# Performance work log

Measured on AMD Instinct MI355X. Metric: run time of the kernel, lower is better.

The kernel has to match this reference:

```python
"""Hybrid bidirectional encoder trunk: DEPTH interleaved post-norm (DeepNorm) layers.

Layer i uses token mixer (i mod 2): 0 = chunked gMLP spatial gating, 1 = LongNet-style
dilated sliding-window attention with partial rotary. Every layer is followed by a dense
SwiGLU FFN and a gated per-layer input embedding.

The same parameter arrays are applied to two request groups:
  x_prompt (BATCH, SEQ, D_MODEL), p_prompt (DEPTH, BATCH, SEQ, 256) -> y_prompt (BATCH, SEQ, D_MODEL)
  x_sample (DEC_BATCH, DEC_SEQ, D_MODEL), p_sample (DEPTH, DEC_BATCH, DEC_SEQ, 256) -> y_sample
"""
import jax, jax.numpy as jnp
from jax import lax

D_MODEL = 2048
BATCH = 16
SEQ = 2048
DEPTH = 2
DEC_BATCH = 2
DEC_SEQ = 16384

N_MIXERS = 2
N_A_LAYERS = (DEPTH + 1) // 2
N_B_LAYERS = DEPTH // 2
CHUNK = 128
GMLP_WIDTH = D_MODEL
GMLP_GROUPS = 16
GMLP_GROUP_DIM = GMLP_WIDTH // GMLP_GROUPS
HEAD_DIM = 128
HEADS_PER_GROUP = 8
DILATION_PAIRS = ((128, 1), (512, 4), (2048, 16))
N_DIL_GROUPS = len(DILATION_PAIRS)
ATTN_WIDTH = HEADS_PER_GROUP * HEAD_DIM
ROT_DIM = HEAD_DIM // 4
ROPE_THETA = 500000.0
NEG_BIG = -1e30
D_FF = ((8 * D_MODEL + 3 * 256 - 1) // (3 * 256)) * 256
PLE_DIM = 256
DEEPNORM_ALPHA = (2.0 * DEPTH) ** 0.25
DEEPNORM_BETA = (8.0 * DEPTH) ** -0.25
LN_EPS = 1e-5


def layer_norm(x, g, b):
    xf = x.astype(jnp.float32)
    mu = jnp.mean(xf, axis=-1, keepdims=True)
    var = jnp.mean(jnp.square(xf - mu), axis=-1, keepdims=True)
    y = (xf - mu) * lax.rsqrt(var + LN_EPS)
    return (y * g.astype(jnp.float32) + b.astype(jnp.float32)).astype(x.dtype)


def rotary_partial(t, pos):
    half = ROT_DIM // 2
    inv_freq = ROPE_THETA ** (-jnp.arange(0, ROT_DIM, 2, dtype=jnp.float32) / ROT_DIM)
    ang = pos.astype(jnp.float32)[:, None] * inv_freq[None, :]
    cos = jnp.cos(ang)[None, :, None, :]
    sin = jnp.sin(ang)[None, :, None, :]
    tr = t[..., :ROT_DIM].astype(jnp.float32)
    t1, t2 = tr[..., :half], tr[..., half:]
    rot = jnp.concatenate([t1 * cos - t2 * sin, t1 * sin + t2 * cos], axis=-1)
    return jnp.concatenate([rot.astype(t.dtype), t[..., ROT_DIM:]], axis=-1)


def banded_attention(q, k, v, half):
    """Bidirectional banded attention |i - j| <= half on sequences of length L.
    q, k, v: (Bp, L, H, Dh). Returns normalised output (Bp, L, H, Dh) and lse (Bp, L, H)."""
    bp, L, H, dh = q.shape
    blk = 2 * half
    nb = -(-L // blk)
    lp = nb * blk
    qp = jnp.pad(q, ((0, 0), (0, lp - L), (0, 0), (0, 0))).reshape(bp, nb, blk, H, dh)
    pad_k = ((0, 0), (half, lp - L + half), (0, 0), (0, 0))
    kp = jnp.pad(k, pad_k).reshape(bp, nb + 1, blk, H, dh)
    vp = jnp.pad(v, pad_k).reshape(bp, nb + 1, blk, H, dh)
    kwin = jnp.concatenate([kp[:, :-1], kp[:, 1:]], axis=2)
    vwin = jnp.concatenate([vp[:, :-1], vp[:, 1:]], axis=2)
    s = jnp.einsum('bnqhd,bnkhd->bnhqk', qp.astype(jnp.float32), kwin.astype(jnp.float32))
    a = jnp.arange(blk)[:, None]
    c = jnp.arange(2 * blk)[None, :]
    rel = c - a
    band = (rel >= 0) & (rel <= 2 * half)
    j = jnp.arange(nb)[:, None, None] * blk + c[None] - half
    mask = band[None] & (j >= 0) & (j < L)
    s = jnp.where(mask[None, :, None], s, NEG_BIG)
    m = jnp.max(s, axis=-1, keepdims=True)
    p = jnp.exp(s - m)
    den = jnp.sum(p, axis=-1)
    o = jnp.einsum('bnhqk,bnkhd->bnqhd', p, vwin.astype(jnp.float32))
    o = o / jnp.transpose(den, (0, 1, 3, 2))[..., None]
    lse = jnp.transpose(m[..., 0] + jnp.log(den), (0, 1, 3, 2))
    o = o.reshape(bp, lp, H, dh)[:, :L]
    lse = lse.reshape(bp, lp, H)[:, :L]
    return o, lse


def dilated_group(q, k, v, dil, half):
    """Keys gathered by stride dil: residue classes p mod dil form subsequences on which
    query p attends p + m*dil for |m| <= half. q, k, v: (B, S, H, Dh)."""
    b, s, h, dh = q.shape
    L = s // dil

    def to_sub(t):
        return jnp.transpose(t.reshape(b, L, dil, h, dh), (0, 2, 1, 3, 4)).reshape(b * dil, L, h, dh)

    o, lse = banded_attention(to_sub(q), to_sub(k), to_sub(v), half)
    o = jnp.transpose(o.reshape(b, dil, L, h, dh), (0, 2, 1, 3, 4)).reshape(b, s, h, dh)
    lse = jnp.transpose(lse.reshape(b, dil, L, h), (0, 2, 1, 3)).reshape(b, s, h)
    return o, lse


def dilated_attention(x, w_qkv, w_o, pos):
    b, s, _ = x.shape
    qkv = (x @ w_qkv).reshape(b, s, N_DIL_GROUPS, 3, HEADS_PER_GROUP, HEAD_DIM)
    outs, lses = [], []
    for g, (window, dil) in enumerate(DILATION_PAIRS):
        q = rotary_partial(qkv[:, :, g, 0], pos) * (HEAD_DIM ** -0.5)
        k = rotary_partial(qkv[:, :, g, 1], pos)
        v = qkv[:, :, g, 2]
        o, lse = dilated_group(q, k, v, dil, window // (2 * dil))
        outs.append(o)
        lses.append(lse)
    wts = jax.nn.softmax(jnp.stack(lses, axis=0), axis=0)
    o = sum(wts[g][..., None] * outs[g] for g in range(N_DIL_GROUPS))
    return o.astype(x.dtype).reshape(b, s, ATTN_WIDTH) @ w_o


def chunked_gmlp(x, w_in, ln_g, ln_b, w_s, b_s, w_o):
    b, s, _ = x.shape
    h = jax.nn.gelu(x @ w_in, approximate=False)
    u, v = jnp.split(h, 2, axis=-1)
    v = layer_norm(v, ln_g, ln_b).reshape(b, s // CHUNK, CHUNK, GMLP_GROUPS, GMLP_GROUP_DIM)
    v = jnp.einsum('gpq,bnqgc->bnpgc', w_s, v) + jnp.transpose(b_s)[:, :, None]
    return (u * v.reshape(b, s, GMLP_WIDTH)) @ w_o


def swiglu(x, w_gu, w_down):
    g, u = jnp.split(x @ w_gu, 2, axis=-1)
    return (jax.nn.silu(g) * u) @ w_down


def trunk(x, p, w_in_a, ln_v_g, ln_v_b, w_s_a, b_s_a, w_o_a, w_qkv_b, w_o_b,
          ln_mix_g, ln_mix_b, w_ffn_gu, w_ffn_down, ln_ffn_g, ln_ffn_b,
          w_ple_gate, w_ple_proj):
    pos = jnp.arange(x.shape[1], dtype=jnp.float32)
    for i in range(DEPTH):
        j = i // N_MIXERS
        if i % N_MIXERS == 0:
            mix = chunked_gmlp(x, w_in_a[j], ln_v_g[j], ln_v_b[j], w_s_a[j], b_s_a[j], w_o_a[j])
        else:
            mix = dilated_attention(x, w_qkv_b[j], w_o_b[j], pos)
        x = layer_norm(DEEPNORM_ALPHA * x + mix, ln_mix_g[i], ln_mix_b[i])
        x = layer_norm(DEEPNORM_ALPHA * x + swiglu(x, w_ffn_gu[i], w_ffn_down[i]), ln_ffn_g[i], ln_ffn_b[i])
        x = x + jax.nn.sigmoid(x @ w_ple_gate[i]) * (p[i] @ w_ple_proj[i])
    return x


def setup_inputs(seed: int = 0) -> dict:
    key = jax.random.key(seed)
    ks = jax.random.split(key, 24)
    f32 = jnp.float32

    def nrm(k, shape, scale):
        return jax.random.normal(k, shape, f32) * scale

    return {
        "x_prompt": nrm(ks[0], (BATCH, SEQ, D_MODEL), 1.0),
        "x_sample": nrm(ks[1], (DEC_BATCH, DEC_SEQ, D_MODEL), 1.0),
        "p_prompt": nrm(ks[2], (DEPTH, BATCH, SEQ, PLE_DIM), 1.0),
        "p_sample": nrm(ks[3], (DEPTH, DEC_BATCH, DEC_SEQ, PLE_DIM), 1.0),
        "w_in_a": nrm(ks[4], (N_A_LAYERS, D_MODEL, 2 * GMLP_WIDTH), D_MODEL ** -0.5),
        "ln_v_g": 1.0 + nrm(ks[5], (N_A_LAYERS, GMLP_WIDTH), 0.02),
        "ln_v_b": nrm(ks[6], (N_A_LAYERS, GMLP_WIDTH), 0.02),
        "w_s_a": nrm(ks[7], (N_A_LAYERS, GMLP_GROUPS, CHUNK, CHUNK), CHUNK ** -0.5),
        "b_s_a": 1.0 + nrm(ks[8], (N_A_LAYERS, GMLP_GROUPS, CHUNK), 0.01),
        "w_o_a": nrm(ks[9], (N_A_LAYERS, GMLP_WIDTH, D_MODEL), DEEPNORM_BETA * GMLP_WIDTH ** -0.5),
        "w_qkv_b": nrm(ks[10], (N_B_LAYERS, D_MODEL, N_DIL_GROUPS * 3 * ATTN_WIDTH), D_MODEL ** -0.5),
        "w_o_b": nrm(ks[11], (N_B_LAYERS, ATTN_WIDTH, D_MODEL), DEEPNORM_BETA * ATTN_WIDTH ** -0.5),
        "ln_mix_g": 1.0 + nrm(ks[12], (DEPTH, D_MODEL), 0.02),
        "ln_mix_b": nrm(ks[13], (DEPTH, D_MODEL), 0.02),
        "w_ffn_gu": nrm(ks[14], (DEPTH, D_MODEL, 2 * D_FF), D_MODEL ** -0.5),
        "w_ffn_down": nrm(ks[15], (DEPTH, D_FF, D_MODEL), DEEPNORM_BETA * D_FF ** -0.5),
        "ln_ffn_g": 1.0 + nrm(ks[16], (DEPTH, D_MODEL), 0.02),
        "ln_ffn_b": nrm(ks[17], (DEPTH, D_MODEL), 0.02),
        "w_ple_gate": nrm(ks[18], (DEPTH, D_MODEL, D_MODEL), D_MODEL ** -0.5),
        "w_ple_proj": nrm(ks[19], (DEPTH, PLE_DIM, D_MODEL), 0.5 * PLE_DIM ** -0.5),
    }


def reference(x_prompt, x_sample, p_prompt, p_sample, w_in_a, ln_v_g, ln_v_b, w_s_a, b_s_a,
              w_o_a, w_qkv_b, w_o_b, ln_mix_g, ln_mix_b, w_ffn_gu, w_ffn_down, ln_ffn_g,
              ln_ffn_b, w_ple_gate, w_ple_proj):
    y_prompt = trunk(x_prompt, p_prompt, w_in_a, ln_v_g, ln_v_b, w_s_a, b_s_a, w_o_a, w_qkv_b,
                     w_o_b, ln_mix_g, ln_mix_b, w_ffn_gu, w_ffn_down, ln_ffn_g, ln_ffn_b,
                     w_ple_gate, w_ple_proj)
    y_sample = trunk(x_sample, p_sample, w_in_a, ln_v_g, ln_v_b, w_s_a, b_s_a, w_o_a, w_qkv_b,
                     w_o_b, ln_mix_g, ln_mix_b, w_ffn_gu, w_ffn_down, ln_ffn_g, ln_ffn_b,
                     w_ple_gate, w_ple_proj)
    return (y_prompt, y_sample)
```

## Files before the change

kernel.hip:

```cpp
#include <hip/hip_runtime.h>
#include <cstdio>
#include <cstdint>
namespace pg8 {
#define PG8_LAS __attribute__((address_space(3)))
typedef unsigned short bf16_t;
typedef short bf16x8 __attribute__((ext_vector_type(8)));
typedef float f32x4 __attribute__((ext_vector_type(4)));
typedef unsigned u32x4 __attribute__((ext_vector_type(4)));
constexpr int BM = 256, BK = 64, HALF = 128, HTB = HALF * BK * 2  , STAGE_BYTES = 8 * HTB, NXCD = 8, WGM = 8;

__host__ __device__ __forceinline__ int lds_byte(int r, int c) { const int st = (r >> 4) * 2 + (c >> 5), rr = r & 15, cc = c & 31, ob = rr * 64 + cc * 2; return st * 1024 + (ob ^ (((ob >> 9) & 1) << 5)); }
__host__ __device__ __forceinline__ void stage_rc(int b, int& R, int& C) { const int st = b / 1024, sb = b % 1024, swz = sb ^ (((sb >> 9) & 1) << 5); R = (st >> 1) * 16 + swz / 64; C = (st & 1) * 32 + (swz % 64) / 2; }
__host__ __device__ __forceinline__ int perm32(int rho) { const int n = rho >> 4, i = rho & 15; return 8 * (i >> 2) + 4 * n + (i & 3); }

struct Unit { int pm, pn; };
struct Gemm { const bf16_t* A; const bf16_t* Bt; int M, N, K; };

struct StaticOrder {
    int nM, nN, nwg, G, c;
    __host__ __device__ void init(int M, int N, int G_, int c_) { nM = M / BM; nN = N / BM; nwg = nM * nN; G = G_; c = c_; }
    __host__ __device__ bool next(int i, Unit& u) const {
        const long L = (long)i * G + c; if (L >= nwg) return false;
        int wgid = (int)L; { const int q = nwg / NXCD, r = nwg % NXCD, xcd = wgid % NXCD, off = wgid / NXCD; wgid = (xcd < r ? xcd * (q + 1) : r * (q + 1) + (xcd - r) * q) + off; }
        const int nig = WGM * nN, gid = wgid / nig, fm = gid * WGM, gsz = (nM - fm) < WGM ? (nM - fm) : WGM;
        u.pm = fm + ((wgid % nig) % gsz); u.pn = (wgid % nig) / gsz; return true;
    }
    __device__ __forceinline__ void a_ready(const Unit&) const {}
    __device__ __forceinline__ void done(const Unit&) const {}
};
__device__ __forceinline__ unsigned cvt_pk_bf16(float lo, float hi) { unsigned r; asm volatile("v_cvt_pk_bf16_f32 %0, %1, %2" : "=v"(r) : "v"(lo), "v"(hi)); return r; }
typedef float f32x2 __attribute__((ext_vector_type(2)));
__device__ __forceinline__ f32x2 gelu_pk(f32x2 v) {
    const f32x2 av = __builtin_elementwise_abs(v), d = av * 0.2316418882f + 1.0f;
    f32x2 t; t.x = __builtin_amdgcn_rcpf(d.x); t.y = __builtin_amdgcn_rcpf(d.y);
    f32x2 q = t * 0.5307027145f + (-0.7265760135f); q = q * t + 0.7107068705f; q = q * t + (-0.142248368f); q = q * t + 0.127414796f; q = q * t;
    const f32x2 s = (v * v) * (-0.72134752044f);
    f32x2 e; e.x = __builtin_amdgcn_exp2f(s.x); e.y = __builtin_amdgcn_exp2f(s.y);
    const f32x2 m = v * (q * e), r = v - m;
    f32x2 o; o.x = v.x < 0.f ? m.x : r.x; o.y = v.y < 0.f ? m.y : r.y; return o;
}

template <int ACT  > struct EpiBf16 {
    static constexpr bool PERM = true, AFTER_DRAIN = false; static_assert(ACT == 0 || ACT == 1, "EpiBf16: ACT is 0 (none) or 1 (gelu_pk)");
    bf16_t* O; int ldc; const float* bias; int split_cols; size_t split_stride; float scale0;
    __device__ __forceinline__ void operator()(const f32x4 (&acc)[2][2][4][2], const Unit& u, int wr, int wc, int fr, int fq) const {
        const int row0 = u.pm * BM + wr * 64 + fr; int colt = u.pn * BM; bf16_t* base = O;
        float sc = 1.f; if (split_cols) { const int t = colt / split_cols; base += (size_t)t * split_stride; colt -= t * split_cols; if (t == 0) sc = scale0; }
        const int col0 = colt + wc * 32 + 8 * fq, bcol0 = u.pn * BM + wc * 32 + 8 * fq;
        f32x4 bv[2][2];
#pragma unroll
        for (int bj = 0; bj < 2; ++bj)
#pragma unroll
            for (int n = 0; n < 2; ++n) bv[bj][n] = bias ? *(const f32x4*)(bias + bcol0 + bj * HALF + 4 * n) : (f32x4){0.f, 0.f, 0.f, 0.f};
#pragma unroll
        for (int ai = 0; ai < 2; ++ai)
#pragma unroll
            for (int m = 0; m < 4; ++m) { bf16_t* rowp = base + (size_t)(row0 + ai * HALF + m * 16) * ldc + col0;
#pragma unroll
                for (int bj = 0; bj < 2; ++bj) { f32x4 v0 = acc[ai][bj][m][0] + bv[bj][0], v1 = acc[ai][bj][m][1] + bv[bj][1];
                    if (ACT == 1) { f32x2 a = gelu_pk((f32x2){v0[0], v0[1]}), b = gelu_pk((f32x2){v0[2], v0[3]}), c = gelu_pk((f32x2){v1[0], v1[1]}), d = gelu_pk((f32x2){v1[2], v1[3]});
                        v0 = (f32x4){a.x, a.y, b.x, b.y}; v1 = (f32x4){c.x, c.y, d.x, d.y}; }
                    v0 = v0 * sc; v1 = v1 * sc; u32x4 w; w.x = cvt_pk_bf16(v0[0], v0[1]); w.y = cvt_pk_bf16(v0[2], v0[3]); w.z = cvt_pk_bf16(v1[0], v1[1]); w.w = cvt_pk_bf16(v1[2], v1[3]);
                    *(u32x4*)(rowp + bj * HALF) = w; } }
    }
};
}

constexpr int D = 2048, FF = 5632, NGU = 2 * FF, NQKV = 9216, AW = 1024, PLE = 256, HW = 4096;
constexpr int MG = 32768;
constexpr float LN_EPS = 1e-5f;
constexpr float ALPHA = 1.4142135623730951f;
constexpr float QSCALE = 0.08838834764831845f * 1.4426950408889634f;
constexpr float LN2 = 0.6931471805599453f;
constexpr int NWAVES = 8;

constexpr size_t MiB = 1u << 20;
constexpr size_t WS_CTL = 0, CTL_ZERO_BYTES = 65536;
constexpr size_t WS_ROT = 2 * MiB;
constexpr size_t WS_ST1 = 4 * MiB, WS_ST2 = 6 * MiB;
constexpr size_t WS_PART = 8 * MiB;
constexpr size_t WS_VEC = 16 * MiB;
constexpr size_t WS_W_IN = 17 * MiB, WS_W_OA = 33 * MiB, WS_W_S = 41 * MiB, WS_W_QKV = 42 * MiB, WS_W_OB = 78 * MiB;
constexpr size_t WS_W_GU = 82 * MiB, W_GU_STRIDE = 44 * MiB, WS_W_DN = 170 * MiB, W_DN_STRIDE = 22 * MiB;
constexpr size_t WS_W_GT = 214 * MiB, W_GT_STRIDE = 8 * MiB, WS_W_PJ = 230 * MiB, W_PJ_STRIDE = 1 * MiB;
constexpr size_t WS_XB = 232 * MiB;
constexpr size_t WS_BIG = 360 * MiB;
constexpr size_t BIG_H = 0, BIG_GATED = 256 * MiB, BIG_PB = 384 * MiB, BIG_XB2 = 384 * MiB, BIG_HB = 0, BIG_PP = 512 * MiB;
constexpr size_t BIG_QKV = 0, BIG_ATT = 576 * MiB, BIG_LSE = 640 * MiB;
constexpr size_t WS_END = WS_BIG + 643 * MiB;
constexpr int KB32 = 32;
constexpr size_t PART_GU = 0, PART_GU_L = (size_t)2 * KB32 * NGU, PART_GT = 2 * PART_GU_L, PART_GT_L = (size_t)2 * KB32 * D;
constexpr size_t VEC_GU = 0, VEC_GU_L = 2 * NGU, VEC_GT = 2 * VEC_GU_L, VEC_GT_L = 2 * D;
static_assert((PART_GT + 2 * PART_GT_L) * 4 <= 8 * MiB && (VEC_GT + 2 * VEC_GT_L) * 4 <= 1 * MiB, "partials");

constexpr int RING_BYTES = 131072;
constexpr int MISC_OFF = RING_BYTES + 320;
constexpr int STAB_OFF = RING_BYTES + 512;
constexpr int PTAB_OFF = STAB_OFF + 2048;
constexpr int LDS_BYTES = 147456;
static_assert(PTAB_OFF + 8192 <= LDS_BYTES, "LDS map");

#define GAS __attribute__((address_space(1)))
#define LAS __attribute__((address_space(3)))
typedef unsigned short bf16;
typedef unsigned v4u __attribute__((ext_vector_type(4)));
typedef unsigned v2u __attribute__((ext_vector_type(2)));
typedef float f32x4 __attribute__((ext_vector_type(4)));
typedef float f32x2v __attribute__((ext_vector_type(2)));
typedef short bf16x8 __attribute__((ext_vector_type(8)));
typedef short s16x4 __attribute__((ext_vector_type(4)));
#define LDS_WAIT() asm volatile("s_waitcnt lgkmcnt(0)" ::: "memory")
#define VM_WAIT() asm volatile("s_waitcnt vmcnt(0)" ::: "memory")
#define WG_BAR() do { asm volatile("s_waitcnt lgkmcnt(0)" ::: "memory"); __builtin_amdgcn_s_barrier(); asm volatile("" ::: "memory"); } while (0)

__device__ __forceinline__ unsigned f2bf(float f) { unsigned u = __builtin_bit_cast(unsigned, f); return (u + 0x7fffu + ((u >> 16) & 1u)) >> 16; }
__device__ __forceinline__ float bf_round(float f) { return __builtin_bit_cast(float, f2bf(f) << 16); }
__device__ __forceinline__ unsigned pk2(float lo, float hi) { return pg8::cvt_pk_bf16(lo, hi); }
__device__ __forceinline__ float bf_lo(unsigned w) { return __builtin_bit_cast(float, w << 16); }
__device__ __forceinline__ float bf_hi(unsigned w) { return __builtin_bit_cast(float, w & 0xffff0000u); }
__device__ __forceinline__ int opaque_tid() { int t = threadIdx.x; asm volatile("" : "+v"(t)); return t; }
__device__ __forceinline__ float wave_sum(float v) {
#pragma unroll
    for (int o = 1; o < 64; o <<= 1) v += __shfl_xor(v, o);
    return v;
}
__device__ __forceinline__ float fast_exp2(float x) { return __builtin_amdgcn_exp2f(x); }
__device__ __forceinline__ float fast_rcp(float x) { return __builtin_amdgcn_rcpf(x); }
__device__ __forceinline__ float sigmoidf_(float x) { return fast_rcp(1.0f + fast_exp2(-1.4426950408889634f * x)); }
__device__ __forceinline__ unsigned off_b(unsigned row, unsigned ch) { return 256u * row + 16u * (ch ^ (((row & 3u) << 2) | ((row >> 2) & 3u))); }
typedef short v4i16_t __attribute__((ext_vector_type(4)));
__device__ __forceinline__ s16x4 tr_read(LAS const unsigned char* p) { return __builtin_bit_cast(s16x4, __builtin_amdgcn_ds_read_tr16_b64_v4i16((LAS v4i16_t*)p)); }

namespace pg8 {
__device__ __forceinline__ void stab_from_partials(const float* st, int pm, PG8_LAS unsigned char* xl, float eps) {
    const int tid = opaque_tid();
    if (tid < 256) {
        const f32x4* p = (const f32x4*)(st + ((size_t)(pm * BM + tid)) * 16);
        const f32x4 a = p[0], b = p[1], c = p[2], d = p[3];
        const float S = ((a[0] + a[2]) + (b[0] + b[2])) + ((c[0] + c[2]) + (d[0] + d[2]));
        const float Q = ((a[1] + a[3]) + (b[1] + b[3])) + ((c[1] + c[3]) + (d[1] + d[3]));
        const float mean = S * (1.0f / 2048.0f); float var = Q * (1.0f / 2048.0f) - mean * mean; var = var < 0.f ? 0.f : var;
        ((PG8_LAS f32x2*)(xl + (STAB_OFF - RING_BYTES)))[tid] = (f32x2){mean, 1.0f / sqrtf(var + eps)};
    }
    asm volatile("s_waitcnt lgkmcnt(0)" ::: "memory"); __builtin_amdgcn_s_barrier(); asm volatile("" ::: "memory");
}
__device__ __forceinline__ void partials_to_st(float* st, const Unit& u, PG8_LAS unsigned char* xl) {
    asm volatile("s_waitcnt lgkmcnt(0)" ::: "memory"); __builtin_amdgcn_s_barrier(); asm volatile("" ::: "memory");
    const int tid = opaque_tid();
    if (tid < 256) {
        const PG8_LAS f32x4* P = (const PG8_LAS f32x4*)(xl + (PTAB_OFF - RING_BYTES)) + tid * 2;
        const f32x4 a = P[0], b = P[1];
        f32x2 o; o.x = (a[0] + a[2]) + (b[0] + b[2]); o.y = (a[1] + a[3]) + (b[1] + b[3]);
        *(f32x2*)(st + ((size_t)(u.pm * BM + tid) * 8 + u.pn) * 2) = o;
    }
}
struct LaneId { int wr, wc, fr, fq; };
__device__ __forceinline__ LaneId lane_id() { int t = threadIdx.x; asm volatile("" : "+v"(t)); const int wid = __builtin_amdgcn_readfirstlane(t >> 6), lane = t & 63; LaneId L; L.wr = wid >> 2; L.wc = wid & 3; L.fr = lane & 15; L.fq = lane >> 4; return L; }
#define PG8_ROWSUM(s, q, v) do { s += ((v)[0] + (v)[1]) + ((v)[2] + (v)[3]); q += ((v)[0] * (v)[0] + (v)[1] * (v)[1]) + ((v)[2] * (v)[2] + (v)[3] * (v)[3]); } while (0)

template <int ACT> struct EpiPlain {
    static constexpr bool PERM = true, AFTER_DRAIN = false;
    bf16_t* O; int ldc;
    __device__ __forceinline__ void operator()(const f32x4 (&acc)[2][2][4][2], const Unit& u, int, int, int, int) const {
        const LaneId L_ = lane_id(); const int wr = L_.wr, wc = L_.wc, fr = L_.fr, fq = L_.fq;
        const int row0 = u.pm * BM + wr * 64 + fr, col0 = u.pn * BM + wc * 32 + 8 * fq;
#pragma unroll
        for (int ai = 0; ai < 2; ++ai)
#pragma unroll
            for (int m = 0; m < 4; ++m) { bf16_t* rowp = O + (size_t)(row0 + ai * HALF + m * 16) * ldc + col0;
#pragma unroll
                for (int bj = 0; bj < 2; ++bj) { f32x4 v0 = acc[ai][bj][m][0], v1 = acc[ai][bj][m][1];
                    if (ACT == 1) { f32x2 a = gelu_pk((f32x2){v0[0], v0[1]}), b = gelu_pk((f32x2){v0[2], v0[3]}), c = gelu_pk((f32x2){v1[0], v1[1]}), d = gelu_pk((f32x2){v1[2], v1[3]});
                        v0 = (f32x4){a.x, a.y, b.x, b.y}; v1 = (f32x4){c.x, c.y, d.x, d.y}; }
                    u32x4 w; w.x = cvt_pk_bf16(v0[0], v0[1]); w.y = cvt_pk_bf16(v0[2], v0[3]); w.z = cvt_pk_bf16(v1[0], v1[1]); w.w = cvt_pk_bf16(v1[2], v1[3]);
                    *(u32x4*)(rowp + bj * HALF) = w; } }
    }
};
struct EpiQKV {
    static constexpr bool PERM = true, AFTER_DRAIN = false;
    bf16_t* O; const float* rot; int seq_mask; float qscale;
    __device__ __forceinline__ void operator()(const f32x4 (&acc)[2][2][4][2], const Unit& u, int, int, int, int) const {
        const LaneId L_ = lane_id(); const int wr = L_.wr, wc = L_.wc, fr = L_.fr, fq = L_.fq;
        const int colt = u.pn * BM, tsel = (colt % 3072) / 1024;
        const float sc = tsel == 0 ? qscale : 1.0f;
        const bool dorot = (tsel < 2) && (wc == 0);
        const int row0 = u.pm * BM + wr * 64 + fr, col0 = colt + wc * 32 + 8 * fq;
        const float sgn = fq < 2 ? -1.0f : 1.0f;
#pragma unroll
        for (int ai = 0; ai < 2; ++ai)
#pragma unroll
            for (int m = 0; m < 4; ++m) {
                const int row = row0 + ai * HALF + m * 16;
                f32x4 cs[2], sn[2];
                if (dorot) { const float* rp = rot + (size_t)(row & seq_mask) * 32 + 8 * (fq & 1);
                    cs[0] = *(const f32x4*)(rp); cs[1] = *(const f32x4*)(rp + 4); sn[0] = *(const f32x4*)(rp + 16); sn[1] = *(const f32x4*)(rp + 20); }
#pragma unroll
                for (int bj = 0; bj < 2; ++bj) {
                    f32x4 v[2] = {acc[ai][bj][m][0], acc[ai][bj][m][1]};
                    if (dorot) {
#pragma unroll
                        for (int n = 0; n < 2; ++n) { f32x4 pr;
#pragma unroll
                            for (int j = 0; j < 4; ++j) pr[j] = __shfl_xor(v[n][j], 32);
                            v[n] = v[n] * cs[n] + (pr * sn[n]) * sgn; }
                    }
                    v[0] = v[0] * sc; v[1] = v[1] * sc;
                    u32x4 w; w.x = cvt_pk_bf16(v[0][0], v[0][1]); w.y = cvt_pk_bf16(v[0][2], v[0][3]); w.z = cvt_pk_bf16(v[1][0], v[1][1]); w.w = cvt_pk_bf16(v[1][2], v[1][3]);
                    *(u32x4*)(O + (size_t)row * NQKV + col0 + bj * HALF) = w;
                }
            }
    }
};
struct EpiY1 {
    static constexpr bool PERM = true, AFTER_DRAIN = false;
    const float* xin; float* yout; bf16_t* yb; float* st; PG8_LAS unsigned char* xl; float alpha;
    __device__ __forceinline__ void operator()(const f32x4 (&acc)[2][2][4][2], const Unit& u, int, int, int, int) const {
        const LaneId L_ = lane_id(); const int wr = L_.wr, wc = L_.wc, fr = L_.fr, fq = L_.fq;
        const int row0 = u.pm * BM + wr * 64 + fr, col0 = u.pn * BM + wc * 32 + 8 * fq;
        PG8_LAS f32x2* P = (PG8_LAS f32x2*)(xl + (PTAB_OFF - RING_BYTES));
#pragma unroll
        for (int ai = 0; ai < 2; ++ai)
#pragma unroll
            for (int m = 0; m < 4; ++m) {
                const int rl = ai * HALF + wr * 64 + m * 16 + fr; const size_t off = (size_t)(row0 + ai * HALF + m * 16) * D + col0;
                float s = 0.f, q = 0.f;
#pragma unroll
                for (int bj = 0; bj < 2; ++bj) {
                    const f32x4 x0 = *(const f32x4*)(xin + off + bj * HALF), x1 = *(const f32x4*)(xin + off + bj * HALF + 4);
                    const f32x4 y0 = x0 * alpha + acc[ai][bj][m][0], y1 = x1 * alpha + acc[ai][bj][m][1];
                    *(f32x4*)(yout + off + bj * HALF) = y0; *(f32x4*)(yout + off + bj * HALF + 4) = y1;
                    u32x4 w; w.x = cvt_pk_bf16(y0[0], y0[1]); w.y = cvt_pk_bf16(y0[2], y0[3]); w.z = cvt_pk_bf16(y1[0], y1[1]); w.w = cvt_pk_bf16(y1[2], y1[3]);
                    *(u32x4*)(yb + off + bj * HALF) = w;
                    PG8_ROWSUM(s, q, y0); PG8_ROWSUM(s, q, y1);
                }
                s += __shfl_xor(s, 16); q += __shfl_xor(q, 16); s += __shfl_xor(s, 32); q += __shfl_xor(q, 32);
                if (fq == 0) P[rl * 4 + wc] = (f32x2){s, q};
                asm volatile("" ::: "memory");
            }
        partials_to_st(st, u, xl);
    }
};
struct EpiGU {
    static constexpr bool PERM = true, AFTER_DRAIN = false;
    const float* st; const float* cs; const float* bw; bf16_t* H; PG8_LAS unsigned char* xl; float eps;
    __device__ __forceinline__ void operator()(const f32x4 (&acc)[2][2][4][2], const Unit& u, int, int, int, int) const {
        const LaneId L_ = lane_id(); const int wr = L_.wr, wc = L_.wc, fr = L_.fr, fq = L_.fq;
        stab_from_partials(st, u.pm, xl, eps);
        const PG8_LAS f32x2* S = (const PG8_LAS f32x2*)(xl + (STAB_OFF - RING_BYTES));
        const int row0 = u.pm * BM + wr * 64 + fr, col0 = u.pn * BM + wc * 32 + 8 * fq, hcol0 = u.pn * HALF + wc * 32 + 8 * fq;
        f32x4 csv[2][2], bwv[2][2];
#pragma unroll
        for (int bj = 0; bj < 2; ++bj)
#pragma unroll
            for (int n = 0; n < 2; ++n) { csv[bj][n] = *(const f32x4*)(cs + col0 + bj * HALF + 4 * n); bwv[bj][n] = *(const f32x4*)(bw + col0 + bj * HALF + 4 * n); }
#pragma unroll
        for (int ai = 0; ai < 2; ++ai)
#pragma unroll
            for (int m = 0; m < 4; ++m) {
                const int rl = ai * HALF + wr * 64 + m * 16 + fr; const f32x2 sr = S[rl];
                f32x4 h[2];
#pragma unroll
                for (int n = 0; n < 2; ++n) {
                    const f32x4 g = (acc[ai][0][m][n] - csv[0][n] * sr.x) * sr.y + bwv[0][n];
                    const f32x4 uu = (acc[ai][1][m][n] - csv[1][n] * sr.x) * sr.y + bwv[1][n];
#pragma unroll
                    for (int j = 0; j < 4; ++j) h[n][j] = g[j] * __builtin_amdgcn_rcpf(1.0f + __builtin_amdgcn_exp2f(-1.4426950408889634f * g[j])) * uu[j];
                }
                u32x4 w; w.x = cvt_pk_bf16(h[0][0], h[0][1]); w.y = cvt_pk_bf16(h[0][2], h[0][3]); w.z = cvt_pk_bf16(h[1][0], h[1][1]); w.w = cvt_pk_bf16(h[1][2], h[1][3]);
                *(u32x4*)(H + (size_t)(row0 + ai * HALF + m * 16) * FF + hcol0) = w;
            }
    }
};
struct EpiY2 {
    static constexpr bool PERM = true, AFTER_DRAIN = false;
    float* y; bf16_t* yb; const float* st1; float* st2; const float* lng; const float* lnb; PG8_LAS unsigned char* xl; float alpha, eps;
    __device__ __forceinline__ void operator()(const f32x4 (&acc)[2][2][4][2], const Unit& u, int, int, int, int) const {
        const LaneId L_ = lane_id(); const int wr = L_.wr, wc = L_.wc, fr = L_.fr, fq = L_.fq;
        stab_from_partials(st1, u.pm, xl, eps);
        const PG8_LAS f32x2* S = (const PG8_LAS f32x2*)(xl + (STAB_OFF - RING_BYTES));
        PG8_LAS f32x2* P = (PG8_LAS f32x2*)(xl + (PTAB_OFF - RING_BYTES));
        const int row0 = u.pm * BM + wr * 64 + fr, col0 = u.pn * BM + wc * 32 + 8 * fq;
        f32x4 gv[2][2], bv[2][2];
#pragma unroll
        for (int bj = 0; bj < 2; ++bj)
#pragma unroll
            for (int n = 0; n < 2; ++n) { gv[bj][n] = *(const f32x4*)(lng + col0 + bj * HALF + 4 * n); bv[bj][n] = *(const f32x4*)(lnb + col0 + bj * HALF + 4 * n); }
#pragma unroll
        for (int ai = 0; ai < 2; ++ai)
#pragma unroll
            for (int m = 0; m < 4; ++m) {
                const int rl = ai * HALF + wr * 64 + m * 16 + fr; const size_t off = (size_t)(row0 + ai * HALF + m * 16) * D + col0; const f32x2 sr = S[rl];
                float s = 0.f, q = 0.f;
#pragma unroll
                for (int bj = 0; bj < 2; ++bj) {
                    const f32x4 a0 = *(const f32x4*)(y + off + bj * HALF), a1 = *(const f32x4*)(y + off + bj * HALF + 4);
                    const f32x4 x0 = ((a0 - sr.x) * sr.y) * gv[bj][0] + bv[bj][0], x1 = ((a1 - sr.x) * sr.y) * gv[bj][1] + bv[bj][1];
                    const f32x4 y0 = x0 * alpha + acc[ai][bj][m][0], y1 = x1 * alpha + acc[ai][bj][m][1];
                    *(f32x4*)(y + off + bj * HALF) = y0; *(f32x4*)(y + off + bj * HALF + 4) = y1;
                    u32x4 w; w.x = cvt_pk_bf16(y0[0], y0[1]); w.y = cvt_pk_bf16(y0[2], y0[3]); w.z = cvt_pk_bf16(y1[0], y1[1]); w.w = cvt_pk_bf16(y1[2], y1[3]);
                    *(u32x4*)(yb + off + bj * HALF) = w;
                    PG8_ROWSUM(s, q, y0); PG8_ROWSUM(s, q, y1);
                }
                s += __shfl_xor(s, 16); q += __shfl_xor(q, 16); s += __shfl_xor(s, 32); q += __shfl_xor(q, 32);
                if (fq == 0) P[rl * 4 + wc] = (f32x2){s, q};
                asm volatile("" ::: "memory");
            }
        partials_to_st(st2, u, xl);
    }
};
struct EpiPLE {
    static constexpr bool PERM = true, AFTER_DRAIN = false;
    float* y; bf16_t* xb; const bf16_t* pp; const float* st2; const float* lng; const float* lnb; const float* cs; const float* bw; PG8_LAS unsigned char* xl; float eps;
    __device__ __forceinline__ void operator()(const f32x4 (&acc)[2][2][4][2], const Unit& u, int, int, int, int) const {
        const LaneId L_ = lane_id(); const int wr = L_.wr, wc = L_.wc, fr = L_.fr, fq = L_.fq;
        stab_from_partials(st2, u.pm, xl, eps);
        const PG8_LAS f32x2* S = (const PG8_LAS f32x2*)(xl + (STAB_OFF - RING_BYTES));
        const int row0 = u.pm * BM + wr * 64 + fr, col0 = u.pn * BM + wc * 32 + 8 * fq;
#pragma unroll
        for (int bj = 0; bj < 2; ++bj) {
            f32x4 gv[2], bv[2], csv[2], bwv[2];
#pragma unroll
            for (int n = 0; n < 2; ++n) { const int c = col0 + bj * HALF + 4 * n; gv[n] = *(const f32x4*)(lng + c); bv[n] = *(const f32x4*)(lnb + c); csv[n] = *(const f32x4*)(cs + c); bwv[n] = *(const f32x4*)(bw + c); }
#pragma unroll
            for (int ai = 0; ai < 2; ++ai)
#pragma unroll
                for (int m = 0; m < 4; ++m) {
                    const int rl = ai * HALF + wr * 64 + m * 16 + fr; const size_t off = (size_t)(row0 + ai * HALF + m * 16) * D + col0 + bj * HALF; const f32x2 sr = S[rl];
                    const f32x4 a0 = *(const f32x4*)(y + off), a1 = *(const f32x4*)(y + off + 4);
                    const u32x4 pw = *(const u32x4*)(pp + off);
                    f32x4 p0, p1; p0[0] = bf_lo(pw.x); p0[1] = bf_hi(pw.x); p0[2] = bf_lo(pw.y); p0[3] = bf_hi(pw.y); p1[0] = bf_lo(pw.z); p1[1] = bf_hi(pw.z); p1[2] = bf_lo(pw.w); p1[3] = bf_hi(pw.w);
                    const f32x4 x0 = ((a0 - sr.x) * sr.y) * gv[0] + bv[0], x1 = ((a1 - sr.x) * sr.y) * gv[1] + bv[1];
                    const f32x4 t0 = (acc[ai][bj][m][0] - csv[0] * sr.x) * sr.y + bwv[0], t1 = (acc[ai][bj][m][1] - csv[1] * sr.x) * sr.y + bwv[1];
                    f32x4 o0, o1;
#pragma unroll
                    for (int j = 0; j < 4; ++j) { o0[j] = x0[j] + sigmoidf_(t0[j]) * p0[j]; o1[j] = x1[j] + sigmoidf_(t1[j]) * p1[j]; }
                    *(f32x4*)(y + off) = o0; *(f32x4*)(y + off + 4) = o1;
                    if (xb) { u32x4 w; w.x = cvt_pk_bf16(o0[0], o0[1]); w.y = cvt_pk_bf16(o0[2], o0[3]); w.z = cvt_pk_bf16(o1[0], o1[1]); w.w = cvt_pk_bf16(o1[2], o1[3]); *(u32x4*)(xb + off) = w; }
                    asm volatile("" ::: "memory");
                }
        }
    }
};
}
namespace pg8 {
template <class Epi, class Sched, bool ALIGN_EPI = false, bool SP2 = false>
__device__ __forceinline__ void gemm_phase(PG8_LAS unsigned char* lds, const Gemm g, const Sched& S, const Epi& E) {
    int tid_ = threadIdx.x; asm volatile("" : "+v"(tid_)); const int tid = tid_, wid = __builtin_amdgcn_readfirstlane(tid >> 6), lane = tid & 63, wr = wid >> 2, wc = wid & 3, fr = lane & 15, fq = lane >> 4;
    const int K = g.K, nt = K / BK;
    unsigned voffA[2], voffB[2];
#pragma unroll
    for (int i = 0; i < 2; ++i) { int R, C; stage_rc(tid * 16 + i * 8192, R, C); const int Rb = Epi::PERM ? ((R & ~31) + perm32(R & 31)) : R;
        voffA[i] = (unsigned)(R * K + C) * 2u; voffB[i] = (unsigned)(Rb * K + C) * 2u; }
    const size_t kstep = (size_t)(BK * 2);
    const size_t hstep = (size_t)HALF * K * 2;
    const size_t tstep = 2 * hstep;
    const unsigned ldsw = (unsigned)wid * 1024u;
    const int aoff = lds_byte(wr * 64 + fr, fq * 8), boff = lds_byte(wc * 32 + fr, fq * 8);
#define PG8_SA(b, h) (((b) * 2 + (h)) * HTB)
#define PG8_SB(b, h) ((4 + (b) * 2 + (h)) * HTB)
#define PG8_STAGE(bufoff, gbase, voff) do { _Pragma("unroll") for (int _i = 0; _i < 2; ++_i) \
        __builtin_amdgcn_global_load_lds((const unsigned*)((const char*)(gbase) + (voff)[_i]), (PG8_LAS unsigned*)(lds + (bufoff) + ldsw + _i * 8192), 16, 0, 0); } while (0)
#define PG8_LDA(dst, b, h) do { _Pragma("unroll") for (int m = 0; m < 4; ++m) _Pragma("unroll") for (int k = 0; k < 2; ++k) dst[m][k] = *(const PG8_LAS bf16x8*)(lds + PG8_SA(b, h) + aoff + m * 2048 + k * 1024); } while (0)
#define PG8_LDB(dst, b, h) do { _Pragma("unroll") for (int n = 0; n < 2; ++n) _Pragma("unroll") for (int k = 0; k < 2; ++k) dst[n][k] = *(const PG8_LAS bf16x8*)(lds + PG8_SB(b, h) + boff + n * 2048 + k * 1024); } while (0)
#define PG8_MMA(ai, bj, At, Bt) do { __builtin_amdgcn_s_setprio(1); _Pragma("unroll") for (int m = 0; m < 4; ++m) _Pragma("unroll") for (int n = 0; n < 2; ++n) _Pragma("unroll") for (int k = 0; k < 2; ++k) \
        acc[ai][bj][m][n] = __builtin_amdgcn_mfma_f32_16x16x32_bf16(Bt[n][k], At[m][k], acc[ai][bj][m][n], 0, 0, 0); __builtin_amdgcn_s_setprio(0); } while (0)
#define PG8_WAIT_V(n) asm volatile("s_waitcnt vmcnt(" #n ")" ::: "memory")
#define PG8_WAIT_L(n) asm volatile("s_waitcnt lgkmcnt(" #n ")" ::: "memory")
#define PG8_BAR __builtin_amdgcn_s_barrier()
#define PG8_SCHED __builtin_amdgcn_sched_barrier(0)
    Unit cur, nxt; int ui = 0;
    if (!S.next(0, cur)) return;
    f32x4 acc[2][2][4][2];
#pragma unroll
    for (int a = 0; a < 2; ++a)
#pragma unroll
        for (int b = 0; b < 2; ++b)
#pragma unroll
            for (int m = 0; m < 4; ++m)
#pragma unroll
                for (int n = 0; n < 2; ++n) acc[a][b][m][n] = (f32x4){0.f, 0.f, 0.f, 0.f};
    bf16x8 At[4][2], B0[2][2], B1[2][2];
    const char* cA = (const char*)g.A + (size_t)cur.pm * tstep; const char* cB = (const char*)g.Bt + (size_t)cur.pn * tstep;
    S.a_ready(cur);
    if constexpr (SP2) {
        PG8_STAGE(PG8_SB(0, 0), cB, voffB); PG8_STAGE(PG8_SB(0, 1), cB + hstep, voffB); PG8_STAGE(PG8_SA(0, 0), cA, voffA); PG8_STAGE(PG8_SA(0, 1), cA + hstep, voffA);
        if (wr == 1) PG8_BAR;
        PG8_WAIT_V(2); PG8_BAR;
        PG8_STAGE(PG8_SB(1, 0), cB + kstep, voffB); PG8_STAGE(PG8_SA(1, 0), cA + kstep, voffA); PG8_STAGE(PG8_SB(1, 1), cB + hstep + kstep, voffB);
        PG8_WAIT_V(6); PG8_BAR;
    } else {
        PG8_STAGE(PG8_SB(0, 0), cB, voffB); PG8_STAGE(PG8_SA(0, 0), cA, voffA); PG8_STAGE(PG8_SB(0, 1), cB + hstep, voffB); PG8_STAGE(PG8_SA(0, 1), cA + hstep, voffA);
        if (wr == 1) PG8_BAR;
        PG8_WAIT_V(4); PG8_BAR;
        PG8_STAGE(PG8_SB(1, 0), cB + kstep, voffB); PG8_STAGE(PG8_SA(1, 0), cA + kstep, voffA); PG8_STAGE(PG8_SB(1, 1), cB + hstep + kstep, voffB);
        PG8_WAIT_V(6); PG8_BAR;
    }
    for (;;) {
        const bool has_next = S.next(ui + 1, nxt);
        const char* nA = has_next ? (const char*)g.A + (size_t)nxt.pm * tstep : cA; const char* nB = has_next ? (const char*)g.Bt + (size_t)nxt.pn * tstep : cB;
        for (int t = 0; t < nt; t += 2) {
            const bool last = (t == nt - 2);
            const char* a1 = cA + (size_t)(t + 1) * kstep;
            const char* a2 = last ? nA : cA + (size_t)(t + 2) * kstep; const char* b2 = last ? nB : cB + (size_t)(t + 2) * kstep;
            const char* a3 = a2 + kstep; const char* b3 = b2 + kstep;
            if (last && has_next) S.a_ready(nxt);
            if constexpr (SP2) {
            PG8_LDB(B0, 0, 0); PG8_LDB(B1, 0, 1); PG8_SCHED; PG8_LDA(At, 0, 0); PG8_STAGE(PG8_SA(1, 1), a1 + hstep, voffA);
            PG8_WAIT_V(8); PG8_WAIT_L(0); PG8_BAR; PG8_MMA(0, 0, At, B0); PG8_MMA(0, 1, At, B1); PG8_BAR; PG8_SCHED;
            PG8_LDA(At, 0, 1); PG8_STAGE(PG8_SB(0, 0), b2, voffB); PG8_STAGE(PG8_SB(0, 1), b2 + hstep, voffB); PG8_STAGE(PG8_SA(0, 0), a2, voffA);
            PG8_WAIT_V(8); PG8_WAIT_L(0); PG8_BAR; PG8_MMA(1, 0, At, B0); PG8_MMA(1, 1, At, B1); PG8_BAR; PG8_SCHED;
            PG8_LDB(B0, 1, 0); PG8_LDB(B1, 1, 1); PG8_SCHED; PG8_LDA(At, 1, 0); PG8_STAGE(PG8_SA(0, 1), a2 + hstep, voffA);
            PG8_WAIT_V(8); PG8_WAIT_L(0); PG8_BAR; PG8_MMA(0, 0, At, B0); PG8_MMA(0, 1, At, B1); PG8_BAR; PG8_SCHED;
            PG8_LDA(At, 1, 1); PG8_STAGE(PG8_SB(1, 0), b3, voffB); PG8_STAGE(PG8_SB(1, 1), b3 + hstep, voffB); PG8_STAGE(PG8_SA(1, 0), a3, voffA);
            PG8_WAIT_V(8); PG8_WAIT_L(0); PG8_BAR; PG8_MMA(1, 0, At, B0); PG8_MMA(1, 1, At, B1); PG8_BAR; PG8_SCHED;
            } else {
            PG8_LDB(B0, 0, 0); PG8_SCHED; PG8_LDA(At, 0, 0); PG8_STAGE(PG8_SA(1, 1), a1 + hstep, voffA);
            PG8_WAIT_L(8); PG8_BAR; PG8_WAIT_L(0); PG8_MMA(0, 0, At, B0); PG8_BAR; PG8_SCHED;
            PG8_LDB(B1, 0, 1); PG8_STAGE(PG8_SB(0, 0), b2, voffB);
            PG8_BAR; PG8_WAIT_L(0); PG8_MMA(0, 1, At, B1); PG8_BAR;
            PG8_LDA(At, 0, 1); PG8_STAGE(PG8_SA(0, 0), a2, voffA);
            PG8_BAR; PG8_WAIT_L(0); PG8_MMA(1, 0, At, B0); PG8_BAR; PG8_SCHED;
            PG8_STAGE(PG8_SB(0, 1), b2 + hstep, voffB);
            PG8_WAIT_V(6); PG8_BAR; PG8_MMA(1, 1, At, B1); PG8_BAR;
            PG8_LDB(B0, 1, 0); PG8_SCHED; PG8_LDA(At, 1, 0); PG8_STAGE(PG8_SA(0, 1), a2 + hstep, voffA);
            PG8_WAIT_L(8); PG8_BAR; PG8_WAIT_L(0); PG8_MMA(0, 0, At, B0); PG8_BAR; PG8_SCHED;
            PG8_LDB(B1, 1, 1); PG8_STAGE(PG8_SB(1, 0), b3, voffB);
            PG8_BAR; PG8_WAIT_L(0); PG8_MMA(0, 1, At, B1); PG8_BAR;
            PG8_LDA(At, 1, 1); PG8_STAGE(PG8_SA(1, 0), a3, voffA);
            PG8_BAR; PG8_WAIT_L(0); PG8_MMA(1, 0, At, B0); PG8_BAR; PG8_SCHED;
            PG8_STAGE(PG8_SB(1, 1), b3 + hstep, voffB);
            PG8_WAIT_V(6); PG8_BAR; PG8_MMA(1, 1, At, B1); PG8_BAR;
            }
        }
        if constexpr (ALIGN_EPI) { if (wr == 0) PG8_BAR; }
        if constexpr (!Epi::AFTER_DRAIN) { E(acc, cur, wr, wc, fr, fq); S.done(cur); }
        if (!has_next) break;
#pragma unroll
        for (int a = 0; a < 2; ++a)
#pragma unroll
            for (int b = 0; b < 2; ++b)
#pragma unroll
                for (int m = 0; m < 4; ++m)
#pragma unroll
                    for (int n = 0; n < 2; ++n) acc[a][b][m][n] = (f32x4){0.f, 0.f, 0.f, 0.f};
        cur = nxt; cA = nA; cB = nB; ++ui;
        if constexpr (ALIGN_EPI) { if (wr == 1) PG8_BAR; }
    }
    PG8_WAIT_V(0);
    if constexpr (!ALIGN_EPI) { if (wr == 0) PG8_BAR; }
    PG8_BAR;
    if constexpr (Epi::AFTER_DRAIN) { E.fused(acc, cur, wr, wc, fr, fq, lds, wid, lane); S.done(cur); }
#undef PG8_SA
#undef PG8_SB
#undef PG8_STAGE
#undef PG8_LDA
#undef PG8_LDB
#undef PG8_MMA
#undef PG8_WAIT_V
#undef PG8_WAIT_L
#undef PG8_BAR
#undef PG8_SCHED
}
}
#define XB_TMO      128
#define XB_XCNT(j)  (256  + 64 * (j))
#define XB_XSUB(j)  (1280 + 64 * (j))
#define XB_XGEN(j)  (2304 + 64 * (j))
#define XB_TOP      3328
#define XB_TOPGEN   3392
#define XCD_BAR_WORDS 3456
#define XB_SPIN_CAP (1u << 18)

__device__ __forceinline__ unsigned xb_ld(unsigned* p)              { return __hip_atomic_load(p, __ATOMIC_RELAXED, __HIP_MEMORY_SCOPE_AGENT); }
__device__ __forceinline__ unsigned xb_add(unsigned* p, unsigned v) { return __hip_atomic_fetch_add(p, v, __ATOMIC_RELAXED, __HIP_MEMORY_SCOPE_AGENT); }
__device__ __forceinline__ unsigned xb_xcc_id() { return (unsigned)__builtin_amdgcn_s_getreg((3 << 11) | 20) & 0xFu; }
#define XB_SPIN(cond, bar) do { unsigned _sp = 0; while (cond) { __builtin_amdgcn_s_sleep(1); \
    if ((++_sp & 255u) == 0u) { if (xb_ld(&(bar)[XB_TMO])) break; if (_sp > XB_SPIN_CAP) { atomicAdd(&(bar)[XB_TMO], 1u); break; } } } } while (0)

struct XcdBarrier {
    unsigned* bar; unsigned x;
    volatile LAS unsigned* st;
};

__device__ __forceinline__ XcdBarrier xcd_barrier_post(unsigned* bar, volatile LAS unsigned* st) {
    XcdBarrier b; b.bar = bar; b.x = xb_xcc_id(); b.st = st;
    if (threadIdx.x == 0) (void)xb_add(&bar[XB_XCNT(b.x)], 1u);
    return b;
}
__device__ __forceinline__ void xcd_barrier_complete(unsigned* bar, unsigned x, unsigned& nloc, unsigned& nx) {
    const unsigned G = gridDim.x * gridDim.y * gridDim.z;
    unsigned sum, cnt, mine, sp = 0u;
    for (;;) {
        sum = 0u; cnt = 0u; mine = 0u;
#pragma unroll
        for (unsigned j = 0; j < 16; ++j) { const unsigned c = xb_ld(&bar[XB_XCNT(j)]); sum += c; cnt += (c > 0u) ? 1u : 0u; mine = (j == x) ? c : mine; }
        if (sum == G) break;
        __builtin_amdgcn_s_sleep(1);
        if ((++sp & 255u) == 0u) { if (xb_ld(&bar[XB_TMO])) break; if (sp > XB_SPIN_CAP) { atomicAdd(&bar[XB_TMO], 1u); break; } }
    }
    nloc = mine > 0u ? mine : 1u; nx = cnt > 0u ? cnt : 1u;
}

__device__ __forceinline__ void xcd_barrier(const XcdBarrier& b) {
    asm volatile("s_waitcnt vmcnt(0)" ::: "memory");
    __syncthreads();
    if (threadIdx.x == 0) {
        unsigned* bar = b.bar;
        __builtin_amdgcn_s_waitcnt(0);
        unsigned nloc = b.st[0], nx = b.st[1];
        if (nloc == 0u) { xcd_barrier_complete(bar, b.x, nloc, nx); b.st[0] = nloc; b.st[1] = nx; }
        const unsigned old = xb_add(&bar[XB_XSUB(b.x)], 1u);
        const unsigned gen = old / nloc;
        if (old + 1u == (gen + 1u) * nloc) {
            __builtin_amdgcn_fence(__ATOMIC_RELEASE, "agent");
            asm volatile("s_waitcnt vmcnt(0)" ::: "memory");
            const unsigned og = xb_add(&bar[XB_TOP], 1u);
            const unsigned tg = og / nx;
            if (og + 1u == (tg + 1u) * nx) xb_add(&bar[XB_TOPGEN], 1u);
            else XB_SPIN(xb_ld(&bar[XB_TOPGEN]) == tg, bar);
            __builtin_amdgcn_fence(__ATOMIC_ACQUIRE, "agent");
            xb_add(&bar[XB_XGEN(b.x)], 1u);
            asm volatile("s_waitcnt vmcnt(0)" ::: "memory");
        } else {
            XB_SPIN(xb_ld(&bar[XB_XGEN(b.x)]) == gen, bar);
            __builtin_amdgcn_fence(__ATOMIC_ACQUIRE, "agent");
            asm volatile("s_waitcnt vmcnt(0)" ::: "memory");
        }
    }
    __syncthreads();
}

__device__ const float kInvFreq[16] = {1.000000000e+00f, 4.403665960e-01f, 1.939227432e-01f, 8.539710194e-02f, 3.760603070e-02f, 1.656044088e-02f, 7.292664610e-03f, 3.211446106e-03f,
                                       1.414213562e-03f, 6.227724371e-04f, 2.742481884e-04f, 1.207697351e-04f, 5.318295734e-05f, 2.341999971e-05f, 1.031338525e-05f, 4.541670478e-06f};

__device__ __forceinline__ void sincos_f64(float angf, float& so, float& co) {
    const double a = (double)angf;
    const double k = __builtin_rint(a * 0.63661977236758134308);
    const double r = __builtin_fma(-k, 6.123233995736766e-17, __builtin_fma(-k, 1.5707963267948966, a));
    const double r2 = r * r;
    double s = -7.6471637318198164759e-13; s = s * r2 + 1.6059043836821614599e-10; s = s * r2 - 2.5052108385441718775e-8; s = s * r2 + 2.7557319223985890653e-6;
    s = s * r2 - 1.9841269841269841270e-4; s = s * r2 + 8.3333333333333333333e-3; s = s * r2 - 1.6666666666666666667e-1; s = s * r2 * r + r;
    double c = 4.7794773323873852974e-14; c = c * r2 - 1.1470745597729724714e-11; c = c * r2 + 2.0876756987868098979e-9; c = c * r2 - 2.7557319223985890653e-7;
    c = c * r2 + 2.4801587301587301587e-5; c = c * r2 - 1.3888888888888888889e-3; c = c * r2 + 4.1666666666666666667e-2; c = c * r2 - 0.5; c = c * r2 + 1.0;
    const int q = (int)((long long)k & 3);
    const double sv = (q == 0) ? s : (q == 1) ? c : (q == 2) ? -s : -c;
    const double cv = (q == 0) ? c : (q == 1) ? -s : (q == 2) ? -c : s;
    so = (float)sv; co = (float)cv;
}

struct TJob { const float* W; int K, N; bf16* WT; int mode; const float* g; const float* b; float* pcs; float* pbw; };
__device__ __forceinline__ void tr_item(const TJob& J, LAS float* scr, int item, int lane) {
    const int nblk = J.N / 32, kb = item / nblk, nb = item - kb * nblk, k0 = 64 * kb, n0 = 32 * nb;
#pragma unroll 8
    for (int i = 0; i < 32; ++i) { const int kk = 2 * i + (lane >> 5); scr[kk * 33 + (lane & 31)] = J.W[(size_t)(k0 + kk) * J.N + n0 + (lane & 31)]; }
    LDS_WAIT(); asm volatile("" ::: "memory");
    int drow0 = n0;
    if (J.mode == 2) { const int isup = n0 >= FF ? 1 : 0, hc = n0 - isup * FF; drow0 = 256 * (hc >> 7) + 128 * isup + (hc & 127); }
    const int c = lane & 7;
    float gk[8];
#pragma unroll
    for (int j = 0; j < 8; ++j) gk[j] = J.mode ? J.g[k0 + 8 * c + j] : 1.0f;
#pragma unroll
    for (int j = 0; j < 4; ++j) { const int n = (lane >> 3) + 8 * j; const LAS float* s = scr + (8 * c) * 33 + n;
        v4u o; o.x = pk2(s[0 * 33] * gk[0], s[1 * 33] * gk[1]); o.y = pk2(s[2 * 33] * gk[2], s[3 * 33] * gk[3]); o.z = pk2(s[4 * 33] * gk[4], s[5 * 33] * gk[5]); o.w = pk2(s[6 * 33] * gk[6], s[7 * 33] * gk[7]);
        *(GAS v4u*)(J.WT + (size_t)(drow0 + n) * J.K + k0 + 8 * c) = o; }
    if (J.mode) {
        float cs = 0.f, bw = 0.f; const int kh = (lane >> 5) * 32;
#pragma unroll 8
        for (int t = 0; t < 32; ++t) { const int kk = kh + t; const float w = scr[kk * 33 + (lane & 31)]; cs += bf_round(w * J.g[k0 + kk]); bw += w * J.b[k0 + kk]; }
        cs += __shfl_xor(cs, 32); bw += __shfl_xor(bw, 32);
        if (lane < 32) { J.pcs[(size_t)kb * J.N + drow0 + lane] = cs; J.pbw[(size_t)kb * J.N + drow0 + lane] = bw; }
    }
    LDS_WAIT(); asm volatile("" ::: "memory");
}

struct Args { const float* in[20]; float* out; unsigned char* ws; int ph_lo, ph_hi; };
#define CAS __attribute__((address_space(4)))
__device__ __forceinline__ const unsigned char CAS* kargs_() { const unsigned char CAS* p = (const unsigned char CAS*)__builtin_amdgcn_kernarg_segment_ptr(); asm volatile("" : "+s"(p)); return p; }
__device__ __forceinline__ const float* arg_in(int i) { return (const float*)(const GAS float*)*(const float* const CAS*)(kargs_() + 8 * i); }
__device__ __forceinline__ float* arg_out() { return (float*)(GAS float*)*(float* const CAS*)(kargs_() + 160); }
__device__ __forceinline__ unsigned char* arg_ws() { return (unsigned char*)(GAS unsigned char*)*(unsigned char* const CAS*)(kargs_() + 168); }
static_assert(sizeof(Args) == 184, "Args layout");

__device__ __forceinline__ TJob make_job(int id) {
    unsigned char* ws = arg_ws(); float* part = (float*)(ws + WS_PART);
    TJob J; J.mode = 0; J.g = nullptr; J.b = nullptr; J.pcs = nullptr; J.pbw = nullptr;
    switch (id) {
    case 0: J.W = arg_in(4); J.K = D; J.N = HW; J.WT = (bf16*)(ws + WS_W_IN); break;
    case 1: J.W = arg_in(9); J.K = D; J.N = D; J.WT = (bf16*)(ws + WS_W_OA); break;
    case 2: J.W = arg_in(10); J.K = D; J.N = NQKV; J.WT = (bf16*)(ws + WS_W_QKV); break;
    case 3: J.W = arg_in(11); J.K = AW; J.N = D; J.WT = (bf16*)(ws + WS_W_OB); break;
    case 4: case 5: { const int l = id - 4; J.W = arg_in(14) + (size_t)l * D * NGU; J.K = D; J.N = NGU; J.WT = (bf16*)(ws + WS_W_GU + l * W_GU_STRIDE); J.mode = 2;
        J.g = arg_in(12) + l * D; J.b = arg_in(13) + l * D; J.pcs = part + PART_GU + l * PART_GU_L; J.pbw = J.pcs + (size_t)KB32 * NGU; break; }
    case 6: case 7: { const int l = id - 6; J.W = arg_in(15) + (size_t)l * FF * D; J.K = FF; J.N = D; J.WT = (bf16*)(ws + WS_W_DN + l * W_DN_STRIDE); break; }
    case 8: case 9: { const int l = id - 8; J.W = arg_in(18) + (size_t)l * D * D; J.K = D; J.N = D; J.WT = (bf16*)(ws + WS_W_GT + l * W_GT_STRIDE); J.mode = 1;
        J.g = arg_in(16) + l * D; J.b = arg_in(17) + l * D; J.pcs = part + PART_GT + l * PART_GT_L; J.pbw = J.pcs + (size_t)KB32 * D; break; }
    default: { const int l = id - 10; J.W = arg_in(19) + (size_t)l * PLE * D; J.K = PLE; J.N = D; J.WT = (bf16*)(ws + WS_W_PJ + l * W_PJ_STRIDE); break; }
    }
    return J;
}
__device__ __forceinline__ int job_items(int id) {
    switch (id) { case 0: return (D / 64) * (HW / 32); case 1: return (D / 64) * (D / 32); case 2: return (D / 64) * (NQKV / 32); case 3: return (AW / 64) * (D / 32);
        case 4: case 5: return (D / 64) * (NGU / 32); case 6: case 7: return (FF / 64) * (D / 32); case 8: case 9: return (D / 64) * (D / 32); default: return (PLE / 64) * (D / 32); }
}

__device__ __forceinline__ void conv_bf16(const float* src, bf16* dst, size_t n8, size_t gt, size_t nthr) {
    for (size_t i = gt; i < n8; i += nthr) {
        const f32x4 a = *(const GAS f32x4*)(src + 8 * i), b = *(const GAS f32x4*)(src + 8 * i + 4);
        v4u o; o.x = pk2(a[0], a[1]); o.y = pk2(a[2], a[3]); o.z = pk2(b[0], b[1]); o.w = pk2(b[2], b[3]);
        *(GAS v4u*)(dst + 8 * i) = o;
    }
}

__device__ __forceinline__ void prologue_phase(LAS unsigned char* lds, int G) {
    const int tid = opaque_tid(), lane = tid & 63, wave = tid >> 6;
    LAS float* scr = (LAS float*)(lds + wave * 16384);
    const int gw = blockIdx.x * NWAVES + wave, NGW = G * NWAVES;
#pragma unroll 1
    for (int id = 0; id < 12; ++id) {
        const TJob J = make_job(id); const int ni = job_items(id);
#pragma unroll 1
        for (int it = gw; it < ni; it += NGW) tr_item(J, scr, it, lane);
    }
    const size_t gt = (size_t)blockIdx.x * 512 + tid, nthr = (size_t)G * 512;
    conv_bf16(arg_in(7), (bf16*)(arg_ws() + WS_W_S), (size_t)16 * 128 * 128 / 8, gt, nthr);
    float* rot = (float*)(arg_ws() + WS_ROT);
    for (size_t i = gt; i < (size_t)16384 * 16; i += nthr) { const int pos = (int)(i >> 4), f = (int)(i & 15); float s, c; sincos_f64((float)pos * kInvFreq[f], s, c); rot[pos * 32 + f] = c; rot[pos * 32 + 16 + f] = s; }
}
__device__ __forceinline__ void finalize_vecs(int G) {
    const float* part = (const float*)(arg_ws() + WS_PART); float* vec = (float*)(arg_ws() + WS_VEC);
    const int gt = blockIdx.x * 512 + opaque_tid(), nthr = G * 512;
    for (int i = gt; i < 2 * 2 * NGU; i += nthr) {
        const float* p = part + PART_GU + (size_t)(i / NGU) * KB32 * NGU + (i % NGU); float s = 0.f;
        for (int kb = 0; kb < KB32; ++kb) s += p[(size_t)kb * NGU];
        vec[VEC_GU + i] = s;
    }
    for (int i = gt; i < 2 * 2 * D; i += nthr) {
        const float* p = part + PART_GT + (size_t)(i / D) * KB32 * D + (i % D); float s = 0.f;
        for (int kb = 0; kb < KB32; ++kb) s += p[(size_t)kb * D];
        vec[VEC_GT + i] = s;
    }
}

__device__ __forceinline__ void sgu_phase(LAS unsigned char* lds, const bf16* H, bf16* GATED, const bf16* WS, const float* bs, const float* lng, const float* lnb, int G) {
    const int tid = opaque_tid(), lane = tid & 63, wave = tid >> 6, i16 = lane & 15, kq = lane >> 4;
    LAS f32x2v* SV = (LAS f32x2v*)(lds + STAB_OFF);
#pragma unroll 1
    for (int chunk = blockIdx.x; chunk < MG / 128; chunk += G) {
        const size_t row0 = (size_t)chunk * 128;
#pragma unroll 1
        for (int rr = 0; rr < 16; ++rr) {
            const int r = wave * 16 + rr; const bf16* vrow = H + (row0 + r) * HW + D;
            v4u d[4]; float x[32]; float s = 0.f;
#pragma unroll
            for (int j = 0; j < 4; ++j) d[j] = *(const GAS v4u*)(vrow + 8 * (lane + 64 * j));
#pragma unroll
            for (int j = 0; j < 4; ++j) { x[8 * j + 0] = bf_lo(d[j].x); x[8 * j + 1] = bf_hi(d[j].x); x[8 * j + 2] = bf_lo(d[j].y); x[8 * j + 3] = bf_hi(d[j].y);
                x[8 * j + 4] = bf_lo(d[j].z); x[8 * j + 5] = bf_hi(d[j].z); x[8 * j + 6] = bf_lo(d[j].w); x[8 * j + 7] = bf_hi(d[j].w); }
#pragma unroll
            for (int j = 0; j < 32; ++j) s += x[j];
            const float mean = wave_sum(s) * (1.0f / D); float s2 = 0.f;
#pragma unroll
            for (int j = 0; j < 32; ++j) { const float t = x[j] - mean; s2 += t * t; }
            const float rstd = 1.0f / sqrtf(wave_sum(s2) * (1.0f / D) + LN_EPS);
            if (lane == 0) SV[r] = (f32x2v){mean, rstd};
        }
        WG_BAR();
        const int p = 16 * wave + i16;
#pragma unroll 1
        for (int g = 0; g < 16; ++g) {
            LAS unsigned char* img = lds + (g & 1) * 32768;
#pragma unroll
            for (int n = 0; n < 4; ++n) {
                const int id = tid + 512 * n, q = id >> 4, ch = id & 15; const int c0 = g * 128 + ch * 8;
                const v4u d = *(const GAS v4u*)(H + (row0 + q) * HW + D + c0);
                const f32x2v sr = SV[q];
                const f32x4 g0 = *(const GAS f32x4*)(lng + c0), g1 = *(const GAS f32x4*)(lng + c0 + 4), b0 = *(const GAS f32x4*)(lnb + c0), b1 = *(const GAS f32x4*)(lnb + c0 + 4);
                f32x4 x0, x1; x0[0] = bf_lo(d.x); x0[1] = bf_hi(d.x); x0[2] = bf_lo(d.y); x0[3] = bf_hi(d.y); x1[0] = bf_lo(d.z); x1[1] = bf_hi(d.z); x1[2] = bf_lo(d.w); x1[3] = bf_hi(d.w);
                x0 = ((x0 - sr.x) * sr.y) * g0 + b0; x1 = ((x1 - sr.x) * sr.y) * g1 + b1;
                v4u o; o.x = pk2(x0[0], x0[1]); o.y = pk2(x0[2], x0[3]); o.z = pk2(x1[0], x1[1]); o.w = pk2(x1[2], x1[3]);
                *(LAS v4u*)(img + off_b(q, ch)) = o;
            }
            bf16x8 wf[4];
#pragma unroll
            for (int s = 0; s < 4; ++s) wf[s] = *(const GAS bf16x8*)(WS + ((size_t)(g * 128 + p)) * 128 + 32 * s + 8 * kq);
            const float bias = bs[g * 128 + p];
            WG_BAR();
            f32x4 acc[8];
#pragma unroll
            for (int ct = 0; ct < 8; ++ct) {
                f32x4 c4 = (f32x4){0.f, 0.f, 0.f, 0.f};
#pragma unroll
                for (int s = 0; s < 4; ++s) {
                    const unsigned qq = (unsigned)(i16 >> 2), pp = (unsigned)(lane & 3);
                    const s16x4 lo = tr_read(img + off_b(32 * s + 8 * kq + qq, 2 * ct + (pp >> 1)) + 8 * (pp & 1));
                    const s16x4 hi = tr_read(img + off_b(32 * s + 8 * kq + 4 + qq, 2 * ct + (pp >> 1)) + 8 * (pp & 1));
                    const bf16x8 af = __builtin_shufflevector(lo, hi, 0, 1, 2, 3, 4, 5, 6, 7);
                    c4 = __builtin_amdgcn_mfma_f32_16x16x32_bf16(af, wf[s], c4, 0, 0, 0);
                }
                acc[ct] = c4;
            }
#pragma unroll
            for (int ct = 0; ct < 8; ++ct) {
                const int c = g * 128 + 16 * ct + 4 * kq;
                const v2u uw = *(const GAS v2u*)(H + (row0 + p) * HW + c);
                const float o0 = (acc[ct][0] + bias) * bf_lo(uw.x), o1 = (acc[ct][1] + bias) * bf_hi(uw.x), o2 = (acc[ct][2] + bias) * bf_lo(uw.y), o3 = (acc[ct][3] + bias) * bf_hi(uw.y);
                v2u ow; ow.x = pk2(o0, o1); ow.y = pk2(o2, o3);
                *(GAS v2u*)(GATED + (row0 + p) * D + c) = ow;
            }
        }
        WG_BAR();
    }
}

__device__ __forceinline__ void attn_phase(LAS unsigned char* lds, bf16* QKV, float* LSE, int S, int G) {
    const int tid = opaque_tid(), lane = tid & 63, wave = tid >> 6, iq = lane & 15, kq = lane >> 4;
    LAS unsigned char* Kimg = lds; LAS unsigned char* Vimg = lds + 65536;
    const int tps = S >> 7;
#pragma unroll 1
    for (int u = blockIdx.x; u < 3 * 8 * (MG / 128); u += G) {
        const int g = u / (8 * (MG / 128)), rem = u - g * (8 * (MG / 128)), h = rem & 7, ts = rem >> 3;
        const int ldil = 2 * g, dil = 1 << ldil;
        const int b = ts / tps, wslot = ts - b * tps;
        const int L = S >> ldil, tpr = L >> 7;
        const int r = wslot / tpr, it = wslot - r * tpr, i0 = it * 128;
        const size_t tok0 = (size_t)b * S + r;
        bf16* Qb = QKV + g * 3072 + h * 128; const bf16* Kb = Qb + 1024; const bf16* Vb = Qb + 2048;
#pragma unroll
        for (int n = 0; n < 8; ++n) {
            const int id = tid + 512 * n, kl = id >> 4, ch = id & 15, j = i0 - 64 + kl;
            v4u kv = (v4u){0u, 0u, 0u, 0u}, vv = (v4u){0u, 0u, 0u, 0u};
            if (j >= 0 && j < L) { const size_t off = (tok0 + (size_t)j * dil) * NQKV + ch * 8; kv = *(const GAS v4u*)(Kb + off); vv = *(const GAS v4u*)(Vb + off); }
            *(LAS v4u*)(Kimg + off_b(kl, ch)) = kv; *(LAS v4u*)(Vimg + off_b(kl, ch)) = vv;
        }
        const int qi = i0 + 16 * wave + iq; const size_t qtok = tok0 + (size_t)qi * dil;
        bf16x8 qf[4];
#pragma unroll
        for (int s = 0; s < 4; ++s) qf[s] = *(const GAS bf16x8*)(Qb + qtok * NQKV + 32 * s + 8 * kq);
        WG_BAR();
        f32x4 st[9];
#pragma unroll
        for (int T = 0; T < 9; ++T) {
            f32x4 c4 = (f32x4){0.f, 0.f, 0.f, 0.f};
#pragma unroll
            for (int s = 0; s < 4; ++s) { const bf16x8 kf = *(const LAS bf16x8*)(Kimg + off_b(16 * wave + 16 * T + iq, 4 * s + kq)); c4 = __builtin_amdgcn_mfma_f32_16x16x32_bf16(kf, qf[s], c4, 0, 0, 0); }
            st[T] = c4;
        }
        float mx = -3.0e38f;
#pragma unroll
        for (int T = 0; T < 9; ++T)
#pragma unroll
            for (int e = 0; e < 4; ++e) { const int kr = 16 * T + 4 * kq + e - iq, j = i0 + 16 * wave - 64 + 16 * T + 4 * kq + e;
                const bool ok = (kr >= 0) && (kr <= 128) && (j >= 0) && (j < L); st[T][e] = ok ? st[T][e] : -1.0e30f; mx = fmaxf(mx, st[T][e]); }
        mx = fmaxf(mx, __shfl_xor(mx, 16)); mx = fmaxf(mx, __shfl_xor(mx, 32));
        float den = 0.f;
#pragma unroll
        for (int T = 0; T < 9; ++T)
#pragma unroll
            for (int e = 0; e < 4; ++e) { const float pv = fast_exp2(st[T][e] - mx); st[T][e] = pv; den += pv; }
        den += __shfl_xor(den, 16); den += __shfl_xor(den, 32);
        bf16x8 pf[5];
#pragma unroll
        for (int s2 = 0; s2 < 5; ++s2) {
            v4u w; w.x = pk2(st[2 * s2][0], st[2 * s2][1]); w.y = pk2(st[2 * s2][2], st[2 * s2][3]);
            if (s2 < 4) { w.z = pk2(st[2 * s2 + 1][0], st[2 * s2 + 1][1]); w.w = pk2(st[2 * s2 + 1][2], st[2 * s2 + 1][3]); } else { w.z = 0u; w.w = 0u; }
            pf[s2] = __builtin_bit_cast(bf16x8, w);
        }
        const float inv = 1.0f / den;
        const unsigned qq = (unsigned)(iq >> 2), pp = (unsigned)(lane & 3);
#pragma unroll
        for (int c = 0; c < 8; ++c) {
            f32x4 o4 = (f32x4){0.f, 0.f, 0.f, 0.f};
#pragma unroll
            for (int s2 = 0; s2 < 5; ++s2) {
                unsigned r0 = 16 * wave + 32 * s2 + 4 * kq + qq, r1 = r0 + 16; r1 = r1 > 255u ? 255u : r1;
                const s16x4 lo = tr_read(Vimg + off_b(r0, 2 * c + (pp >> 1)) + 8 * (pp & 1));
                const s16x4 hi = tr_read(Vimg + off_b(r1, 2 * c + (pp >> 1)) + 8 * (pp & 1));
                const bf16x8 vf = __builtin_shufflevector(lo, hi, 0, 1, 2, 3, 4, 5, 6, 7);
                o4 = __builtin_amdgcn_mfma_f32_16x16x32_bf16(vf, pf[s2], o4, 0, 0, 0);
            }
            v2u ow; ow.x = pk2(o4[0] * inv, o4[1] * inv); ow.y = pk2(o4[2] * inv, o4[3] * inv);
            *(GAS v2u*)(Qb + qtok * NQKV + 16 * c + 4 * kq) = ow;
        }
        if (kq == 0) LSE[(qtok * 3 + g) * 8 + h] = (mx + __builtin_amdgcn_logf(den)) * LN2;
        WG_BAR();
    }
}
__device__ __forceinline__ void combine_phase(const bf16* QKV, const float* LSE, bf16* ATT, int G) {
    const size_t gt = (size_t)blockIdx.x * 512 + opaque_tid(), nthr = (size_t)G * 512;
    for (size_t i = gt; i < (size_t)MG * 128; i += nthr) {
        const size_t t = i >> 7; const int ch = (int)(i & 127), h = ch >> 4;
        const float l0 = LSE[(t * 3 + 0) * 8 + h], l1 = LSE[(t * 3 + 1) * 8 + h], l2 = LSE[(t * 3 + 2) * 8 + h];
        const float m = fmaxf(l0, fmaxf(l1, l2));
        float w0 = fast_exp2((l0 - m) * 1.4426950408889634f), w1 = fast_exp2((l1 - m) * 1.4426950408889634f), w2 = fast_exp2((l2 - m) * 1.4426950408889634f);
        const float inv = 1.0f / (w0 + w1 + w2); w0 *= inv; w1 *= inv; w2 *= inv;
        const v4u a = *(const GAS v4u*)(QKV + t * NQKV + ch * 8), b = *(const GAS v4u*)(QKV + t * NQKV + 3072 + ch * 8), c = *(const GAS v4u*)(QKV + t * NQKV + 6144 + ch * 8);
        v4u o;
        o.x = pk2(w0 * bf_lo(a.x) + w1 * bf_lo(b.x) + w2 * bf_lo(c.x), w0 * bf_hi(a.x) + w1 * bf_hi(b.x) + w2 * bf_hi(c.x));
        o.y = pk2(w0 * bf_lo(a.y) + w1 * bf_lo(b.y) + w2 * bf_lo(c.y), w0 * bf_hi(a.y) + w1 * bf_hi(b.y) + w2 * bf_hi(c.y));
        o.z = pk2(w0 * bf_lo(a.z) + w1 * bf_lo(b.z) + w2 * bf_lo(c.z), w0 * bf_hi(a.z) + w1 * bf_hi(b.z) + w2 * bf_hi(c.z));
        o.w = pk2(w0 * bf_lo(a.w) + w1 * bf_lo(b.w) + w2 * bf_lo(c.w), w0 * bf_hi(a.w) + w1 * bf_hi(b.w) + w2 * bf_hi(c.w));
        *(GAS v4u*)(ATT + t * AW + ch * 8) = o;
    }
}

#ifndef MK_PER_PHASE
#define MK_PER_PHASE 0
#endif
constexpr int N_PHASES = 1 + 2 * (1 + 2 + 4 + 3 + 4);

__global__ void __launch_bounds__(NWAVES * 64, 2) trunk_fwd(Args args) {
    extern __shared__ __attribute__((aligned(16))) unsigned char lds_raw[];
    LAS unsigned char* lds = (LAS unsigned char*)lds_raw;
    LAS unsigned char* xl = lds + RING_BYTES;
    const int G = gridDim.x;
    for (int u = threadIdx.x; u < (LDS_BYTES - RING_BYTES) / 4; u += NWAVES * 64) ((LAS unsigned*)(lds + RING_BYTES))[u] = 0u;
    __syncthreads();
    const int lo = args.ph_lo, hi = args.ph_hi;
    XcdBarrier bar; bar.bar = (unsigned*)(arg_ws() + WS_CTL); bar.x = 0; bar.st = (volatile LAS unsigned*)(lds + MISC_OFF) + 8;
    if (hi - lo > 1) bar = xcd_barrier_post((unsigned*)(arg_ws() + WS_CTL), (volatile LAS unsigned*)(lds + MISC_OFF) + 8);
    int pc = 0;
#define RUN_PH (pc >= lo && pc < hi)
#define SEAM() do { if (pc >= lo && pc + 1 < hi) { XcdBarrier b2_ = bar; asm volatile("" : "+s"(b2_.bar), "+s"(b2_.x)); b2_.bar = (unsigned*)(GAS unsigned*)b2_.bar; xcd_barrier(b2_); } ++pc; } while (0)
#define WSP(T, off) ((T*)(arg_ws() + (off)))
#define BIGP(T, off) ((T*)(arg_ws() + WS_BIG + (off)))
#define XOUT(grp) (arg_out() + (size_t)(grp) * MG * D)
#define VECP() ((const float*)(arg_ws() + WS_VEC))

    if (RUN_PH) { prologue_phase(lds, G); }
    SEAM();
#pragma unroll 1
    for (int grp = 0; grp < 2; ++grp) {
        const int S = grp == 0 ? 2048 : 16384;
        if (RUN_PH) {
            conv_bf16(arg_in(grp), WSP(bf16, WS_XB), (size_t)MG * D / 8, (size_t)blockIdx.x * 512 + opaque_tid(), (size_t)G * 512);
            if (grp == 0) finalize_vecs(G);
        }
        SEAM();
#pragma unroll 1
        for (int layer = 0; layer < 2; ++layer) {
            if (layer == 0) {
                if (RUN_PH) {
                    pg8::Gemm g{WSP(bf16, WS_XB), WSP(const bf16, WS_W_IN), MG, HW, D}; pg8::StaticOrder So; So.init(MG, HW, G, (int)blockIdx.x);
                    pg8::EpiPlain<1> E{BIGP(bf16, BIG_H), HW};
                    pg8::gemm_phase<pg8::EpiPlain<1>, pg8::StaticOrder, true, true>(lds, g, So, E);
                }
                SEAM();
                if (RUN_PH) { sgu_phase(lds, BIGP(const bf16, BIG_H), BIGP(bf16, BIG_GATED), WSP(const bf16, WS_W_S), arg_in(8), arg_in(5), arg_in(6), G); }
                SEAM();
            } else {
                if (RUN_PH) {
                    pg8::Gemm g{WSP(bf16, WS_XB), WSP(const bf16, WS_W_QKV), MG, NQKV, D}; pg8::StaticOrder So; So.init(MG, NQKV, G, (int)blockIdx.x);
                    pg8::EpiQKV E{BIGP(bf16, BIG_QKV), WSP(const float, WS_ROT), S - 1, QSCALE};
                    pg8::gemm_phase<pg8::EpiQKV, pg8::StaticOrder, true, true>(lds, g, So, E);
                }
                SEAM();
                if (RUN_PH) { attn_phase(lds, BIGP(bf16, BIG_QKV), BIGP(float, BIG_LSE), S, G); }
                SEAM();
                if (RUN_PH) { combine_phase(BIGP(const bf16, BIG_QKV), BIGP(const float, BIG_LSE), BIGP(bf16, BIG_ATT), G); }
                SEAM();
            }
            if (RUN_PH) {
                conv_bf16(arg_in(2 + grp) + (size_t)layer * MG * PLE, BIGP(bf16, BIG_PB), (size_t)MG * PLE / 8, (size_t)blockIdx.x * 512 + opaque_tid(), (size_t)G * 512);
                pg8::Gemm g{layer == 0 ? BIGP(const bf16, BIG_GATED) : BIGP(const bf16, BIG_ATT), layer == 0 ? WSP(const bf16, WS_W_OA) : WSP(const bf16, WS_W_OB), MG, D, layer == 0 ? D : AW};
                pg8::StaticOrder So; So.init(MG, D, G, (int)blockIdx.x);
                pg8::EpiY1 E{layer == 0 ? arg_in(grp) : (const float*)XOUT(grp), XOUT(grp), WSP(bf16, WS_XB), WSP(float, WS_ST1), xl, ALPHA};
                pg8::gemm_phase<pg8::EpiY1, pg8::StaticOrder, true, true>(lds, g, So, E);
            }
            SEAM();
            if (RUN_PH) {
                { pg8::Gemm g{BIGP(const bf16, BIG_PB), WSP(const bf16, WS_W_PJ + layer * W_PJ_STRIDE), MG, D, PLE}; pg8::StaticOrder So; So.init(MG, D, G, (int)blockIdx.x);
                  pg8::EpiPlain<0> E{BIGP(bf16, BIG_PP), D};
                  pg8::gemm_phase<pg8::EpiPlain<0>, pg8::StaticOrder, true, true>(lds, g, So, E); }
                { pg8::Gemm g{WSP(const bf16, WS_XB), WSP(const bf16, WS_W_GU + layer * W_GU_STRIDE), MG, NGU, D}; pg8::StaticOrder So; So.init(MG, NGU, G, (int)blockIdx.x);
                  pg8::EpiGU E{WSP(const float, WS_ST1), VECP() + VEC_GU + layer * VEC_GU_L, VECP() + VEC_GU + layer * VEC_GU_L + NGU, BIGP(bf16, BIG_HB), xl, LN_EPS};
                  pg8::gemm_phase<pg8::EpiGU, pg8::StaticOrder, true, true>(lds, g, So, E); }
            }
            SEAM();
            if (RUN_PH) {
                pg8::Gemm g{BIGP(const bf16, BIG_HB), WSP(const bf16, WS_W_DN + layer * W_DN_STRIDE), MG, D, FF}; pg8::StaticOrder So; So.init(MG, D, G, (int)blockIdx.x);
                pg8::EpiY2 E{XOUT(grp), BIGP(bf16, BIG_XB2), WSP(const float, WS_ST1), WSP(float, WS_ST2), arg_in(12) + layer * D, arg_in(13) + layer * D, xl, ALPHA, LN_EPS};
                pg8::gemm_phase<pg8::EpiY2, pg8::StaticOrder, true, true>(lds, g, So, E);
            }
            SEAM();
            if (RUN_PH) {
                pg8::Gemm g{BIGP(const bf16, BIG_XB2), WSP(const bf16, WS_W_GT + layer * W_GT_STRIDE), MG, D, D}; pg8::StaticOrder So; So.init(MG, D, G, (int)blockIdx.x);
                pg8::EpiPLE E{XOUT(grp), layer == 0 ? WSP(bf16, WS_XB) : (bf16*)nullptr, BIGP(const bf16, BIG_PP), WSP(const float, WS_ST2), arg_in(16) + layer * D, arg_in(17) + layer * D,
                              VECP() + VEC_GT + layer * VEC_GT_L, VECP() + VEC_GT + layer * VEC_GT_L + D, xl, LN_EPS};
                pg8::gemm_phase<pg8::EpiPLE, pg8::StaticOrder, true, true>(lds, g, So, E);
            }
            SEAM();
        }
    }
#undef RUN_PH
#undef SEAM
}

extern "C" void kernel_launch(void* const* d_in, const int* in_sizes, int n_in, void* d_out, int out_size, void* d_ws, size_t ws_size, hipStream_t stream) {
    static int grid = 0;
    if (grid == 0) {
        if (n_in != 20 || in_sizes[0] != MG * D || in_sizes[1] != MG * D || out_size != 2 * MG * D || ws_size < WS_END) {
            fprintf(stderr, "kernel_launch: unexpected shapes (n_in %d, in0 %d, out %d, ws %zu < %zu); nothing launched\n", n_in, n_in > 0 ? in_sizes[0] : -1, out_size, ws_size, (size_t)WS_END); grid = -1; return; }
        int dev = 0, cus = 0, per_cu = 0;
        if (hipGetDevice(&dev) != hipSuccess || hipDeviceGetAttribute(&cus, hipDeviceAttributeMultiprocessorCount, dev) != hipSuccess) { grid = -1; return; }
        if (hipFuncSetAttribute((const void*)trunk_fwd, hipFuncAttributeMaxDynamicSharedMemorySize, LDS_BYTES) != hipSuccess) { fprintf(stderr, "kernel_launch: hipFuncSetAttribute failed\n"); grid = -1; return; }
        if (hipOccupancyMaxActiveBlocksPerMultiprocessor(&per_cu, (const void*)trunk_fwd, NWAVES * 64, LDS_BYTES) != hipSuccess || per_cu < 1)
            fprintf(stderr, "kernel_launch: note: occupancy query reports %d workgroups per CU\n", per_cu);
        (void)hipGetLastError();
        grid = cus;
    }
    if (grid < 0) return;
    if (hipMemsetAsync((char*)d_ws + WS_CTL, 0, CTL_ZERO_BYTES, stream) != hipSuccess) return;
    Args a{};
    for (int i = 0; i < 20; ++i) a.in[i] = (const float*)d_in[i];
    a.out = (float*)d_out; a.ws = (unsigned char*)d_ws;
#if MK_PER_PHASE
    for (int p = 0; p < N_PHASES; ++p) { a.ph_lo = p; a.ph_hi = p + 1; hipLaunchKernelGGL(trunk_fwd, dim3(grid), dim3(NWAVES * 64), LDS_BYTES, stream, a); }
#else
    a.ph_lo = 0; a.ph_hi = N_PHASES;
    hipLaunchKernelGGL(trunk_fwd, dim3(grid), dim3(NWAVES * 64), LDS_BYTES, stream, a);
#endif
    const hipError_t le = hipPeekAtLastError();
    if (le != hipSuccess) fprintf(stderr, "kernel_launch: launch failed: %s\n", hipGetErrorName(le));
}
```

Baseline: 14.64 ms.

## Switch to fp16 storage and MFMA, and drop the fp32 residual stream

Replaces bf16 packing, unpacking and MFMA with fp16 equivalents. The residual path now keeps only a 16-bit copy in epilogues instead of also reading and writing an fp32 residual, which cuts global memory traffic in the Y1, Y2 and PLE epilogues. It also swaps __shfl_xor for explicit ds_bpermute with a lane id passed in, threads a wave id through the GEMM structures, and wraps phases in REPS repeat loops. The risks are fp16 range overflow in activations and accuracy loss from no longer carrying an fp32 residual between layers.

Result: faster. 14.33 ms (-2.1%).

```diff
diff --git a/kernel.hip b/kernel.hip
--- a/kernel.hip
+++ b/kernel.hip
@@ -14,7 +14,7 @@
 __host__ __device__ __forceinline__ int perm32(int rho) { const int n = rho >> 4, i = rho & 15; return 8 * (i >> 2) + 4 * n + (i & 3); }
 
 struct Unit { int pm, pn; };
-struct Gemm { const bf16_t* A; const bf16_t* Bt; int M, N, K; };
+struct Gemm { const bf16_t* A; const bf16_t* Bt; int M, N, K, wid0; };
 
 struct StaticOrder {
     int nM, nN, nwg, G, c;
@@ -28,7 +28,11 @@
     __device__ __forceinline__ void a_ready(const Unit&) const {}
     __device__ __forceinline__ void done(const Unit&) const {}
 };
-__device__ __forceinline__ unsigned cvt_pk_bf16(float lo, float hi) { unsigned r; asm volatile("v_cvt_pk_bf16_f32 %0, %1, %2" : "=v"(r) : "v"(lo), "v"(hi)); return r; }
+typedef _Float16 h16x2 __attribute__((ext_vector_type(2)));
+typedef _Float16 h16x8 __attribute__((ext_vector_type(8)));
+typedef float f32x2p __attribute__((ext_vector_type(2)));
+__device__ __forceinline__ unsigned cvt_pk16(float lo, float hi) { const f32x2p v = {lo, hi}; return __builtin_bit_cast(unsigned, __builtin_convertvector(v, h16x2)); }
+#define PG8_MFMA16(a, b, c) __builtin_amdgcn_mfma_f32_16x16x32_f16(__builtin_bit_cast(pg8::h16x8, (a)), __builtin_bit_cast(pg8::h16x8, (b)), (c), 0, 0, 0)
 typedef float f32x2 __attribute__((ext_vector_type(2)));
 __device__ __forceinline__ f32x2 gelu_pk(f32x2 v) {
     const f32x2 av = __builtin_elementwise_abs(v), d = av * 0.2316418882f + 1.0f;
@@ -60,7 +64,7 @@
                 for (int bj = 0; bj < 2; ++bj) { f32x4 v0 = acc[ai][bj][m][0] + bv[bj][0], v1 = acc[ai][bj][m][1] + bv[bj][1];
                     if (ACT == 1) { f32x2 a = gelu_pk((f32x2){v0[0], v0[1]}), b = gelu_pk((f32x2){v0[2], v0[3]}), c = gelu_pk((f32x2){v1[0], v1[1]}), d = gelu_pk((f32x2){v1[2], v1[3]});
                         v0 = (f32x4){a.x, a.y, b.x, b.y}; v1 = (f32x4){c.x, c.y, d.x, d.y}; }
-                    v0 = v0 * sc; v1 = v1 * sc; u32x4 w; w.x = cvt_pk_bf16(v0[0], v0[1]); w.y = cvt_pk_bf16(v0[2], v0[3]); w.z = cvt_pk_bf16(v1[0], v1[1]); w.w = cvt_pk_bf16(v1[2], v1[3]);
+                    v0 = v0 * sc; v1 = v1 * sc; u32x4 w; w.x = cvt_pk16(v0[0], v0[1]); w.y = cvt_pk16(v0[2], v0[3]); w.z = cvt_pk16(v1[0], v1[1]); w.w = cvt_pk16(v1[2], v1[3]);
                     *(u32x4*)(rowp + bj * HALF) = w; } }
     }
 };
@@ -113,15 +117,15 @@
 #define VM_WAIT() asm volatile("s_waitcnt vmcnt(0)" ::: "memory")
 #define WG_BAR() do { asm volatile("s_waitcnt lgkmcnt(0)" ::: "memory"); __builtin_amdgcn_s_barrier(); asm volatile("" ::: "memory"); } while (0)
 
-__device__ __forceinline__ unsigned f2bf(float f) { unsigned u = __builtin_bit_cast(unsigned, f); return (u + 0x7fffu + ((u >> 16) & 1u)) >> 16; }
-__device__ __forceinline__ float bf_round(float f) { return __builtin_bit_cast(float, f2bf(f) << 16); }
-__device__ __forceinline__ unsigned pk2(float lo, float hi) { return pg8::cvt_pk_bf16(lo, hi); }
-__device__ __forceinline__ float bf_lo(unsigned w) { return __builtin_bit_cast(float, w << 16); }
-__device__ __forceinline__ float bf_hi(unsigned w) { return __builtin_bit_cast(float, w & 0xffff0000u); }
-__device__ __forceinline__ int opaque_tid() { int t = threadIdx.x; asm volatile("" : "+v"(t)); return t; }
-__device__ __forceinline__ float wave_sum(float v) {
-#pragma unroll
-    for (int o = 1; o < 64; o <<= 1) v += __shfl_xor(v, o);
+__device__ __forceinline__ float bf_round(float f) { return (float)(_Float16)f; }
+__device__ __forceinline__ unsigned pk2(float lo, float hi) { return pg8::cvt_pk16(lo, hi); }
+__device__ __forceinline__ float bf_lo(unsigned w) { return (float)__builtin_bit_cast(pg8::h16x2, w).x; }
+__device__ __forceinline__ float bf_hi(unsigned w) { return (float)__builtin_bit_cast(pg8::h16x2, w).y; }
+__device__ __forceinline__ int opaque_tid(int wid0) { int t; asm volatile("v_mbcnt_lo_u32_b32 %0, -1, 0\n\tv_mbcnt_hi_u32_b32 %0, -1, %0" : "=v"(t)); return (wid0 << 6) | t; }
+__device__ __forceinline__ float shx(float v, int mask, int lane) { return __builtin_bit_cast(float, __builtin_amdgcn_ds_bpermute((lane ^ mask) << 2, __builtin_bit_cast(int, v))); }
+__device__ __forceinline__ float wave_sum(float v, int lane) {
+#pragma unroll
+    for (int o = 1; o < 64; o <<= 1) v += shx(v, o, lane);
     return v;
 }
 __device__ __forceinline__ float fast_exp2(float x) { return __builtin_amdgcn_exp2f(x); }
@@ -132,8 +136,8 @@
 __device__ __forceinline__ s16x4 tr_read(LAS const unsigned char* p) { return __builtin_bit_cast(s16x4, __builtin_amdgcn_ds_read_tr16_b64_v4i16((LAS v4i16_t*)p)); }
 
 namespace pg8 {
-__device__ __forceinline__ void stab_from_partials(const float* st, int pm, PG8_LAS unsigned char* xl, float eps) {
-    const int tid = opaque_tid();
+__device__ __forceinline__ void stab_from_partials(const float* st, int pm, PG8_LAS unsigned char* xl, float eps, int wid0) {
+    const int tid = opaque_tid(wid0);
     if (tid < 256) {
         const f32x4* p = (const f32x4*)(st + ((size_t)(pm * BM + tid)) * 16);
         const f32x4 a = p[0], b = p[1], c = p[2], d = p[3];
@@ -144,9 +148,9 @@
     }
     asm volatile("s_waitcnt lgkmcnt(0)" ::: "memory"); __builtin_amdgcn_s_barrier(); asm volatile("" ::: "memory");
 }
-__device__ __forceinline__ void partials_to_st(float* st, const Unit& u, PG8_LAS unsigned char* xl) {
+__device__ __forceinline__ void partials_to_st(float* st, const Unit& u, PG8_LAS unsigned char* xl, int wid0) {
     asm volatile("s_waitcnt lgkmcnt(0)" ::: "memory"); __builtin_amdgcn_s_barrier(); asm volatile("" ::: "memory");
-    const int tid = opaque_tid();
+    const int tid = opaque_tid(wid0);
     if (tid < 256) {
         const PG8_LAS f32x4* P = (const PG8_LAS f32x4*)(xl + (PTAB_OFF - RING_BYTES)) + tid * 2;
         const f32x4 a = P[0], b = P[1];
@@ -155,14 +159,14 @@
     }
 }
 struct LaneId { int wr, wc, fr, fq; };
-__device__ __forceinline__ LaneId lane_id() { int t = threadIdx.x; asm volatile("" : "+v"(t)); const int wid = __builtin_amdgcn_readfirstlane(t >> 6), lane = t & 63; LaneId L; L.wr = wid >> 2; L.wc = wid & 3; L.fr = lane & 15; L.fq = lane >> 4; return L; }
+__device__ __forceinline__ LaneId lane_id(int wid0) { const int t = opaque_tid(wid0); const int wid = wid0, lane = t & 63; LaneId L; L.wr = wid >> 2; L.wc = wid & 3; L.fr = lane & 15; L.fq = lane >> 4; return L; }
 #define PG8_ROWSUM(s, q, v) do { s += ((v)[0] + (v)[1]) + ((v)[2] + (v)[3]); q += ((v)[0] * (v)[0] + (v)[1] * (v)[1]) + ((v)[2] * (v)[2] + (v)[3] * (v)[3]); } while (0)
 
 template <int ACT> struct EpiPlain {
     static constexpr bool PERM = true, AFTER_DRAIN = false;
-    bf16_t* O; int ldc;
+    bf16_t* O; int ldc; int wid0;
     __device__ __forceinline__ void operator()(const f32x4 (&acc)[2][2][4][2], const Unit& u, int, int, int, int) const {
-        const LaneId L_ = lane_id(); const int wr = L_.wr, wc = L_.wc, fr = L_.fr, fq = L_.fq;
+        const LaneId L_ = lane_id(wid0); const int wr = L_.wr, wc = L_.wc, fr = L_.fr, fq = L_.fq;
         const int row0 = u.pm * BM + wr * 64 + fr, col0 = u.pn * BM + wc * 32 + 8 * fq;
 #pragma unroll
         for (int ai = 0; ai < 2; ++ai)
@@ -172,15 +176,15 @@
                 for (int bj = 0; bj < 2; ++bj) { f32x4 v0 = acc[ai][bj][m][0], v1 = acc[ai][bj][m][1];
                     if (ACT == 1) { f32x2 a = gelu_pk((f32x2){v0[0], v0[1]}), b = gelu_pk((f32x2){v0[2], v0[3]}), c = gelu_pk((f32x2){v1[0], v1[1]}), d = gelu_pk((f32x2){v1[2], v1[3]});
                         v0 = (f32x4){a.x, a.y, b.x, b.y}; v1 = (f32x4){c.x, c.y, d.x, d.y}; }
-                    u32x4 w; w.x = cvt_pk_bf16(v0[0], v0[1]); w.y = cvt_pk_bf16(v0[2], v0[3]); w.z = cvt_pk_bf16(v1[0], v1[1]); w.w = cvt_pk_bf16(v1[2], v1[3]);
+                    u32x4 w; w.x = cvt_pk16(v0[0], v0[1]); w.y = cvt_pk16(v0[2], v0[3]); w.z = cvt_pk16(v1[0], v1[1]); w.w = cvt_pk16(v1[2], v1[3]);
                     *(u32x4*)(rowp + bj * HALF) = w; } }
     }
 };
 struct EpiQKV {
     static constexpr bool PERM = true, AFTER_DRAIN = false;
-    bf16_t* O; const float* rot; int seq_mask; float qscale;
+    bf16_t* O; const float* rot; int seq_mask; float qscale; int wid0;
     __device__ __forceinline__ void operator()(const f32x4 (&acc)[2][2][4][2], const Unit& u, int, int, int, int) const {
-        const LaneId L_ = lane_id(); const int wr = L_.wr, wc = L_.wc, fr = L_.fr, fq = L_.fq;
+        const LaneId L_ = lane_id(wid0); const int wr = L_.wr, wc = L_.wc, fr = L_.fr, fq = L_.fq;
         const int colt = u.pn * BM, tsel = (colt % 3072) / 1024;
         const float sc = tsel == 0 ? qscale : 1.0f;
         const bool dorot = (tsel < 2) && (wc == 0);
@@ -201,21 +205,23 @@
 #pragma unroll
                         for (int n = 0; n < 2; ++n) { f32x4 pr;
 #pragma unroll
-                            for (int j = 0; j < 4; ++j) pr[j] = __shfl_xor(v[n][j], 32);
+                            for (int j = 0; j < 4; ++j) pr[j] = shx(v[n][j], 32, fr + 16 * fq);
                             v[n] = v[n] * cs[n] + (pr * sn[n]) * sgn; }
                     }
                     v[0] = v[0] * sc; v[1] = v[1] * sc;
-                    u32x4 w; w.x = cvt_pk_bf16(v[0][0], v[0][1]); w.y = cvt_pk_bf16(v[0][2], v[0][3]); w.z = cvt_pk_bf16(v[1][0], v[1][1]); w.w = cvt_pk_bf16(v[1][2], v[1][3]);
+                    u32x4 w; w.x = cvt_pk16(v[0][0], v[0][1]); w.y = cvt_pk16(v[0][2], v[0][3]); w.z = cvt_pk16(v[1][0], v[1][1]); w.w = cvt_pk16(v[1][2], v[1][3]);
                     *(u32x4*)(O + (size_t)row * NQKV + col0 + bj * HALF) = w;
                 }
             }
     }
 };
+#define PG8_UNPACK8(W_, v0, v1) do { v0[0] = bf_lo((W_)[0]); v0[1] = bf_hi((W_)[0]); v0[2] = bf_lo((W_)[1]); v0[3] = bf_hi((W_)[1]); v1[0] = bf_lo((W_)[2]); v1[1] = bf_hi((W_)[2]); v1[2] = bf_lo((W_)[3]); v1[3] = bf_hi((W_)[3]); } while (0)
+#define PG8_PACK8(W_, v0, v1) do { (W_)[0] = cvt_pk16(v0[0], v0[1]); (W_)[1] = cvt_pk16(v0[2], v0[3]); (W_)[2] = cvt_pk16(v1[0], v1[1]); (W_)[3] = cvt_pk16(v1[2], v1[3]); } while (0)
 struct EpiY1 {
     static constexpr bool PERM = true, AFTER_DRAIN = false;
-    const float* xin; float* yout; bf16_t* yb; float* st; PG8_LAS unsigned char* xl; float alpha;
+    const float* xin32; const bf16_t* xin16; bf16_t* yb; float* st; PG8_LAS unsigned char* xl; float alpha; int wid0;
     __device__ __forceinline__ void operator()(const f32x4 (&acc)[2][2][4][2], const Unit& u, int, int, int, int) const {
-        const LaneId L_ = lane_id(); const int wr = L_.wr, wc = L_.wc, fr = L_.fr, fq = L_.fq;
+        const LaneId L_ = lane_id(wid0); const int wr = L_.wr, wc = L_.wc, fr = L_.fr, fq = L_.fq;
         const int row0 = u.pm * BM + wr * 64 + fr, col0 = u.pn * BM + wc * 32 + 8 * fq;
         PG8_LAS f32x2* P = (PG8_LAS f32x2*)(xl + (PTAB_OFF - RING_BYTES));
 #pragma unroll
@@ -226,26 +232,27 @@
                 float s = 0.f, q = 0.f;
 #pragma unroll
                 for (int bj = 0; bj < 2; ++bj) {
-                    const f32x4 x0 = *(const f32x4*)(xin + off + bj * HALF), x1 = *(const f32x4*)(xin + off + bj * HALF + 4);
+                    f32x4 x0, x1;
+                    if (xin32) { x0 = *(const f32x4*)(xin32 + off + bj * HALF); x1 = *(const f32x4*)(xin32 + off + bj * HALF + 4); }
+                    else { const u32x4 xw = *(const u32x4*)(xin16 + off + bj * HALF); PG8_UNPACK8(xw, x0, x1); }
                     const f32x4 y0 = x0 * alpha + acc[ai][bj][m][0], y1 = x1 * alpha + acc[ai][bj][m][1];
-                    *(f32x4*)(yout + off + bj * HALF) = y0; *(f32x4*)(yout + off + bj * HALF + 4) = y1;
-                    u32x4 w; w.x = cvt_pk_bf16(y0[0], y0[1]); w.y = cvt_pk_bf16(y0[2], y0[3]); w.z = cvt_pk_bf16(y1[0], y1[1]); w.w = cvt_pk_bf16(y1[2], y1[3]);
+                    u32x4 w; PG8_PACK8(w, y0, y1);
                     *(u32x4*)(yb + off + bj * HALF) = w;
                     PG8_ROWSUM(s, q, y0); PG8_ROWSUM(s, q, y1);
                 }
-                s += __shfl_xor(s, 16); q += __shfl_xor(q, 16); s += __shfl_xor(s, 32); q += __shfl_xor(q, 32);
+                { const int ln_ = fr + 16 * fq; s += shx(s, 16, ln_); q += shx(q, 16, ln_); s += shx(s, 32, ln_); q += shx(q, 32, ln_); }
                 if (fq == 0) P[rl * 4 + wc] = (f32x2){s, q};
                 asm volatile("" ::: "memory");
             }
-        partials_to_st(st, u, xl);
+        partials_to_st(st, u, xl, wid0);
     }
 };
 struct EpiGU {
     static constexpr bool PERM = true, AFTER_DRAIN = false;
-    const float* st; const float* cs; const float* bw; bf16_t* H; PG8_LAS unsigned char* xl; float eps;
+    const float* st; const float* cs; const float* bw; bf16_t* H; PG8_LAS unsigned char* xl; float eps; int wid0;
     __device__ __forceinline__ void operator()(const f32x4 (&acc)[2][2][4][2], const Unit& u, int, int, int, int) const {
-        const LaneId L_ = lane_id(); const int wr = L_.wr, wc = L_.wc, fr = L_.fr, fq = L_.fq;
-        stab_from_partials(st, u.pm, xl, eps);
+        const LaneId L_ = lane_id(wid0); const int wr = L_.wr, wc = L_.wc, fr = L_.fr, fq = L_.fq;
+        stab_from_partials(st, u.pm, xl, eps, wid0);
         const PG8_LAS f32x2* S = (const PG8_LAS f32x2*)(xl + (STAB_OFF - RING_BYTES));
         const int row0 = u.pm * BM + wr * 64 + fr, col0 = u.pn * BM + wc * 32 + 8 * fq, hcol0 = u.pn * HALF + wc * 32 + 8 * fq;
         f32x4 csv[2][2], bwv[2][2];
@@ -266,17 +273,17 @@
 #pragma unroll
                     for (int j = 0; j < 4; ++j) h[n][j] = g[j] * __builtin_amdgcn_rcpf(1.0f + __builtin_amdgcn_exp2f(-1.4426950408889634f * g[j])) * uu[j];
                 }
-                u32x4 w; w.x = cvt_pk_bf16(h[0][0], h[0][1]); w.y = cvt_pk_bf16(h[0][2], h[0][3]); w.z = cvt_pk_bf16(h[1][0], h[1][1]); w.w = cvt_pk_bf16(h[1][2], h[1][3]);
+                u32x4 w; w.x = cvt_pk16(h[0][0], h[0][1]); w.y = cvt_pk16(h[0][2], h[0][3]); w.z = cvt_pk16(h[1][0], h[1][1]); w.w = cvt_pk16(h[1][2], h[1][3]);
                 *(u32x4*)(H + (size_t)(row0 + ai * HALF + m * 16) * FF + hcol0) = w;
             }
     }
 };
 struct EpiY2 {
     static constexpr bool PERM = true, AFTER_DRAIN = false;
-    float* y; bf16_t* yb; const float* st1; float* st2; const float* lng; const float* lnb; PG8_LAS unsigned char* xl; float alpha, eps;
+    const bf16_t* y1b; bf16_t* yb; const float* st1; float* st2; const float* lng; const float* lnb; PG8_LAS unsigned char* xl; float alpha, eps; int wid0;
     __device__ __forceinline__ void operator()(const f32x4 (&acc)[2][2][4][2], const Unit& u, int, int, int, int) const {
-        const LaneId L_ = lane_id(); const int wr = L_.wr, wc = L_.wc, fr = L_.fr, fq = L_.fq;
-        stab_from_partials(st1, u.pm, xl, eps);
+        const LaneId L_ = lane_id(wid0); const int wr = L_.wr, wc = L_.wc, fr = L_.fr, fq = L_.fq;
+        stab_from_partials(st1, u.pm, xl, eps, wid0);
         const PG8_LAS f32x2* S = (const PG8_LAS f32x2*)(xl + (STAB_OFF - RING_BYTES));
         PG8_LAS f32x2* P = (PG8_LAS f32x2*)(xl + (PTAB_OFF - RING_BYTES));
         const int row0 = u.pm * BM + wr * 64 + fr, col0 = u.pn * BM + wc * 32 + 8 * fq;
@@ -293,27 +300,26 @@
                 float s = 0.f, q = 0.f;
 #pragma unroll
                 for (int bj = 0; bj < 2; ++bj) {
-                    const f32x4 a0 = *(const f32x4*)(y + off + bj * HALF), a1 = *(const f32x4*)(y + off + bj * HALF + 4);
+                    const u32x4 aw = *(const u32x4*)(y1b + off + bj * HALF); f32x4 a0, a1; PG8_UNPACK8(aw, a0, a1);
                     const f32x4 x0 = ((a0 - sr.x) * sr.y) * gv[bj][0] + bv[bj][0], x1 = ((a1 - sr.x) * sr.y) * gv[bj][1] + bv[bj][1];
                     const f32x4 y0 = x0 * alpha + acc[ai][bj][m][0], y1 = x1 * alpha + acc[ai][bj][m][1];
-                    *(f32x4*)(y + off + bj * HALF) = y0; *(f32x4*)(y + off + bj * HALF + 4) = y1;
-                    u32x4 w; w.x = cvt_pk_bf16(y0[0], y0[1]); w.y = cvt_pk_bf16(y0[2], y0[3]); w.z = cvt_pk_bf16(y1[0], y1[1]); w.w = cvt_pk_bf16(y1[2], y1[3]);
+                    u32x4 w; PG8_PACK8(w, y0, y1);
                     *(u32x4*)(yb + off + bj * HALF) = w;
                     PG8_ROWSUM(s, q, y0); PG8_ROWSUM(s, q, y1);
                 }
-                s += __shfl_xor(s, 16); q += __shfl_xor(q, 16); s += __shfl_xor(s, 32); q += __shfl_xor(q, 32);
+                { const int ln_ = fr + 16 * fq; s += shx(s, 16, ln_); q += shx(q, 16, ln_); s += shx(s, 32, ln_); q += shx(q, 32, ln_); }
                 if (fq == 0) P[rl * 4 + wc] = (f32x2){s, q};
                 asm volatile("" ::: "memory");
             }
-        partials_to_st(st2, u, xl);
+        partials_to_st(st2, u, xl, wid0);
     }
 };
 struct EpiPLE {
     static constexpr bool PERM = true, AFTER_DRAIN = false;
-    float* y; bf16_t* xb; const bf16_t* pp; const float* st2; const float* lng; const float* lnb; const float* cs; const float* bw; PG8_LAS unsigned char* xl; float eps;
+    const bf16_t* y2b; float* out32; bf16_t* xb; const bf16_t* pp; const float* st2; const float* lng; const float* lnb; const float* cs; const float* bw; PG8_LAS unsigned char* xl; float eps; int wid0;
     __device__ __forceinline__ void operator()(const f32x4 (&acc)[2][2][4][2], const Unit& u, int, int, int, int) const {
-        const LaneId L_ = lane_id(); const int wr = L_.wr, wc = L_.wc, fr = L_.fr, fq = L_.fq;
-        stab_from_partials(st2, u.pm, xl, eps);
+        const LaneId L_ = lane_id(wid0); const int wr = L_.wr, wc = L_.wc, fr = L_.fr, fq = L_.fq;
+        stab_from_partials(st2, u.pm, xl, eps, wid0);
         const PG8_LAS f32x2* S = (const PG8_LAS f32x2*)(xl + (STAB_OFF - RING_BYTES));
         const int row0 = u.pm * BM + wr * 64 + fr, col0 = u.pn * BM + wc * 32 + 8 * fq;
 #pragma unroll
@@ -326,16 +332,15 @@
 #pragma unroll
                 for (int m = 0; m < 4; ++m) {
                     const int rl = ai * HALF + wr * 64 + m * 16 + fr; const size_t off = (size_t)(row0 + ai * HALF + m * 16) * D + col0 + bj * HALF; const f32x2 sr = S[rl];
-                    const f32x4 a0 = *(const f32x4*)(y + off), a1 = *(const f32x4*)(y + off + 4);
-                    const u32x4 pw = *(const u32x4*)(pp + off);
-                    f32x4 p0, p1; p0[0] = bf_lo(pw.x); p0[1] = bf_hi(pw.x); p0[2] = bf_lo(pw.y); p0[3] = bf_hi(pw.y); p1[0] = bf_lo(pw.z); p1[1] = bf_hi(pw.z); p1[2] = bf_lo(pw.w); p1[3] = bf_hi(pw.w);
+                    const u32x4 aw = *(const u32x4*)(y2b + off); const u32x4 pw = *(const u32x4*)(pp + off);
+                    f32x4 a0, a1, p0, p1; PG8_UNPACK8(aw, a0, a1); PG8_UNPACK8(pw, p0, p1);
                     const f32x4 x0 = ((a0 - sr.x) * sr.y) * gv[0] + bv[0], x1 = ((a1 - sr.x) * sr.y) * gv[1] + bv[1];
                     const f32x4 t0 = (acc[ai][bj][m][0] - csv[0] * sr.x) * sr.y + bwv[0], t1 = (acc[ai][bj][m][1] - csv[1] * sr.x) * sr.y + bwv[1];
                     f32x4 o0, o1;
 #pragma unroll
                     for (int j = 0; j < 4; ++j) { o0[j] = x0[j] + sigmoidf_(t0[j]) * p0[j]; o1[j] = x1[j] + sigmoidf_(t1[j]) * p1[j]; }
-                    *(f32x4*)(y + off) = o0; *(f32x4*)(y + off + 4) = o1;
-                    if (xb) { u32x4 w; w.x = cvt_pk_bf16(o0[0], o0[1]); w.y = cvt_pk_bf16(o0[2], o0[3]); w.z = cvt_pk_bf16(o1[0], o1[1]); w.w = cvt_pk_bf16(o1[2], o1[3]); *(u32x4*)(xb + off) = w; }
+                    if (out32) { *(f32x4*)(out32 + off) = o0; *(f32x4*)(out32 + off + 4) = o1; }
+                    else { u32x4 w; PG8_PACK8(w, o0, o1); *(u32x4*)(xb + off) = w; }
                     asm volatile("" ::: "memory");
                 }
         }
@@ -345,7 +350,7 @@
 namespace pg8 {
 template <class Epi, class Sched, bool ALIGN_EPI = false, bool SP2 = false>
 __device__ __forceinline__ void gemm_phase(PG8_LAS unsigned char* lds, const Gemm g, const Sched& S, const Epi& E) {
-    int tid_ = threadIdx.x; asm volatile("" : "+v"(tid_)); const int tid = tid_, wid = __builtin_amdgcn_readfirstlane(tid >> 6), lane = tid & 63, wr = wid >> 2, wc = wid & 3, fr = lane & 15, fq = lane >> 4;
+    const int tid = opaque_tid(g.wid0), wid = g.wid0, lane = tid & 63, wr = wid >> 2, wc = wid & 3, fr = lane & 15, fq = lane >> 4;
     const int K = g.K, nt = K / BK;
     unsigned voffA[2], voffB[2];
 #pragma unroll
@@ -363,7 +368,7 @@
 #define PG8_LDA(dst, b, h) do { _Pragma("unroll") for (int m = 0; m < 4; ++m) _Pragma("unroll") for (int k = 0; k < 2; ++k) dst[m][k] = *(const PG8_LAS bf16x8*)(lds + PG8_SA(b, h) + aoff + m * 2048 + k * 1024); } while (0)
 #define PG8_LDB(dst, b, h) do { _Pragma("unroll") for (int n = 0; n < 2; ++n) _Pragma("unroll") for (int k = 0; k < 2; ++k) dst[n][k] = *(const PG8_LAS bf16x8*)(lds + PG8_SB(b, h) + boff + n * 2048 + k * 1024); } while (0)
 #define PG8_MMA(ai, bj, At, Bt) do { __builtin_amdgcn_s_setprio(1); _Pragma("unroll") for (int m = 0; m < 4; ++m) _Pragma("unroll") for (int n = 0; n < 2; ++n) _Pragma("unroll") for (int k = 0; k < 2; ++k) \
-        acc[ai][bj][m][n] = __builtin_amdgcn_mfma_f32_16x16x32_bf16(Bt[n][k], At[m][k], acc[ai][bj][m][n], 0, 0, 0); __builtin_amdgcn_s_setprio(0); } while (0)
+        acc[ai][bj][m][n] = PG8_MFMA16(Bt[n][k], At[m][k], acc[ai][bj][m][n]); __builtin_amdgcn_s_setprio(0); } while (0)
 #define PG8_WAIT_V(n) asm volatile("s_waitcnt vmcnt(" #n ")" ::: "memory")
 #define PG8_WAIT_L(n) asm volatile("s_waitcnt lgkmcnt(" #n ")" ::: "memory")
 #define PG8_BAR __builtin_amdgcn_s_barrier()
@@ -478,6 +483,7 @@
     if ((++_sp & 255u) == 0u) { if (xb_ld(&(bar)[XB_TMO])) break; if (_sp > XB_SPIN_CAP) { atomicAdd(&(bar)[XB_TMO], 1u); break; } } } } while (0)
 
 struct XcdBarrier {
+    int wid0;
     unsigned* bar; unsigned x;
     volatile LAS unsigned* st;
 };
@@ -504,7 +510,7 @@
 __device__ __forceinline__ void xcd_barrier(const XcdBarrier& b) {
     asm volatile("s_waitcnt vmcnt(0)" ::: "memory");
     __syncthreads();
-    if (threadIdx.x == 0) {
+    if (opaque_tid(b.wid0) == 0) {
         unsigned* bar = b.bar;
         __builtin_amdgcn_s_waitcnt(0);
         unsigned nloc = b.st[0], nx = b.st[1];
@@ -568,7 +574,7 @@
         float cs = 0.f, bw = 0.f; const int kh = (lane >> 5) * 32;
 #pragma unroll 8
         for (int t = 0; t < 32; ++t) { const int kk = kh + t; const float w = scr[kk * 33 + (lane & 31)]; cs += bf_round(w * J.g[k0 + kk]); bw += w * J.b[k0 + kk]; }
-        cs += __shfl_xor(cs, 32); bw += __shfl_xor(bw, 32);
+        cs += shx(cs, 32, lane); bw += shx(bw, 32, lane);
         if (lane < 32) { J.pcs[(size_t)kb * J.N + drow0 + lane] = cs; J.pbw[(size_t)kb * J.N + drow0 + lane] = bw; }
     }
     LDS_WAIT(); asm volatile("" ::: "memory");
@@ -612,8 +618,8 @@
     }
 }
 
-__device__ __forceinline__ void prologue_phase(LAS unsigned char* lds, int G) {
-    const int tid = opaque_tid(), lane = tid & 63, wave = tid >> 6;
+__device__ __forceinline__ void prologue_phase(LAS unsigned char* lds, int G, int wid0) {
+    const int tid = opaque_tid(wid0), lane = tid & 63, wave = tid >> 6;
     LAS float* scr = (LAS float*)(lds + wave * 16384);
     const int gw = blockIdx.x * NWAVES + wave, NGW = G * NWAVES;
 #pragma unroll 1
@@ -627,9 +633,9 @@
     float* rot = (float*)(arg_ws() + WS_ROT);
     for (size_t i = gt; i < (size_t)16384 * 16; i += nthr) { const int pos = (int)(i >> 4), f = (int)(i & 15); float s, c; sincos_f64((float)pos * kInvFreq[f], s, c); rot[pos * 32 + f] = c; rot[pos * 32 + 16 + f] = s; }
 }
-__device__ __forceinline__ void finalize_vecs(int G) {
+__device__ __forceinline__ void finalize_vecs(int G, int wid0) {
     const float* part = (const float*)(arg_ws() + WS_PART); float* vec = (float*)(arg_ws() + WS_VEC);
-    const int gt = blockIdx.x * 512 + opaque_tid(), nthr = G * 512;
+    const int gt = blockIdx.x * 512 + opaque_tid(wid0), nthr = G * 512;
     for (int i = gt; i < 2 * 2 * NGU; i += nthr) {
         const float* p = part + PART_GU + (size_t)(i / NGU) * KB32 * NGU + (i % NGU); float s = 0.f;
         for (int kb = 0; kb < KB32; ++kb) s += p[(size_t)kb * NGU];
@@ -642,8 +648,8 @@
     }
 }
 
-__device__ __forceinline__ void sgu_phase(LAS unsigned char* lds, const bf16* H, bf16* GATED, const bf16* WS, const float* bs, const float* lng, const float* lnb, int G) {
-    const int tid = opaque_tid(), lane = tid & 63, wave = tid >> 6, i16 = lane & 15, kq = lane >> 4;
+__device__ __forceinline__ void sgu_phase(LAS unsigned char* lds, const bf16* H, bf16* GATED, const bf16* WS, const float* bs, const float* lng, const float* lnb, int G, int wid0) {
+    const int tid = opaque_tid(wid0), lane = tid & 63, wave = tid >> 6, i16 = lane & 15, kq = lane >> 4;
     LAS f32x2v* SV = (LAS f32x2v*)(lds + STAB_OFF);
 #pragma unroll 1
     for (int chunk = blockIdx.x; chunk < MG / 128; chunk += G) {
@@ -659,10 +665,10 @@
                 x[8 * j + 4] = bf_lo(d[j].z); x[8 * j + 5] = bf_hi(d[j].z); x[8 * j + 6] = bf_lo(d[j].w); x[8 * j + 7] = bf_hi(d[j].w); }
 #pragma unroll
             for (int j = 0; j < 32; ++j) s += x[j];
-            const float mean = wave_sum(s) * (1.0f / D); float s2 = 0.f;
+            const float mean = wave_sum(s, lane) * (1.0f / D); float s2 = 0.f;
 #pragma unroll
             for (int j = 0; j < 32; ++j) { const float t = x[j] - mean; s2 += t * t; }
-            const float rstd = 1.0f / sqrtf(wave_sum(s2) * (1.0f / D) + LN_EPS);
+            const float rstd = 1.0f / sqrtf(wave_sum(s2, lane) * (1.0f / D) + LN_EPS);
             if (lane == 0) SV[r] = (f32x2v){mean, rstd};
         }
         WG_BAR();
@@ -696,7 +702,7 @@
                     const s16x4 lo = tr_read(img + off_b(32 * s + 8 * kq + qq, 2 * ct + (pp >> 1)) + 8 * (pp & 1));
                     const s16x4 hi = tr_read(img + off_b(32 * s + 8 * kq + 4 + qq, 2 * ct + (pp >> 1)) + 8 * (pp & 1));
                     const bf16x8 af = __builtin_shufflevector(lo, hi, 0, 1, 2, 3, 4, 5, 6, 7);
-                    c4 = __builtin_amdgcn_mfma_f32_16x16x32_bf16(af, wf[s], c4, 0, 0, 0);
+                    c4 = PG8_MFMA16(af, wf[s], c4);
                 }
                 acc[ct] = c4;
             }
@@ -713,8 +719,8 @@
     }
 }
 
-__device__ __forceinline__ void attn_phase(LAS unsigned char* lds, bf16* QKV, float* LSE, int S, int G) {
-    const int tid = opaque_tid(), lane = tid & 63, wave = tid >> 6, iq = lane & 15, kq = lane >> 4;
+__device__ __forceinline__ void attn_phase(LAS unsigned char* lds, bf16* QKV, float* LSE, int S, int G, bool dry, int wid0) {
+    const int tid = opaque_tid(wid0), lane = tid & 63, wave = tid >> 6, iq = lane & 15, kq = lane >> 4;
     LAS unsigned char* Kimg = lds; LAS unsigned char* Vimg = lds + 65536;
     const int tps = S >> 7;
 #pragma unroll 1
@@ -743,7 +749,7 @@
         for (int T = 0; T < 9; ++T) {
             f32x4 c4 = (f32x4){0.f, 0.f, 0.f, 0.f};
 #pragma unroll
-            for (int s = 0; s < 4; ++s) { const bf16x8 kf = *(const LAS bf16x8*)(Kimg + off_b(16 * wave + 16 * T + iq, 4 * s + kq)); c4 = __builtin_amdgcn_mfma_f32_16x16x32_bf16(kf, qf[s], c4, 0, 0, 0); }
+            for (int s = 0; s < 4; ++s) { const bf16x8 kf = *(const LAS bf16x8*)(Kimg + off_b(16 * wave + 16 * T + iq, 4 * s + kq)); c4 = PG8_MFMA16(kf, qf[s], c4); }
             st[T] = c4;
         }
         float mx = -3.0e38f;
@@ -752,13 +758,13 @@
 #pragma unroll
             for (int e = 0; e < 4; ++e) { const int kr = 16 * T + 4 * kq + e - iq, j = i0 + 16 * wave - 64 + 16 * T + 4 * kq + e;
                 const bool ok = (kr >= 0) && (kr <= 128) && (j >= 0) && (j < L); st[T][e] = ok ? st[T][e] : -1.0e30f; mx = fmaxf(mx, st[T][e]); }
-        mx = fmaxf(mx, __shfl_xor(mx, 16)); mx = fmaxf(mx, __shfl_xor(mx, 32));
+        mx = fmaxf(mx, shx(mx, 16, lane)); mx = fmaxf(mx, shx(mx, 32, lane));
         float den = 0.f;
 #pragma unroll
         for (int T = 0; T < 9; ++T)
 #pragma unroll
             for (int e = 0; e < 4; ++e) { const float pv = fast_exp2(st[T][e] - mx); st[T][e] = pv; den += pv; }
-        den += __shfl_xor(den, 16); den += __shfl_xor(den, 32);
+        den += shx(den, 16, lane); den += shx(den, 32, lane);
         bf16x8 pf[5];
 #pragma unroll
         for (int s2 = 0; s2 < 5; ++s2) {
@@ -777,17 +783,17 @@
                 const s16x4 lo = tr_read(Vimg + off_b(r0, 2 * c + (pp >> 1)) + 8 * (pp & 1));
                 const s16x4 hi = tr_read(Vimg + off_b(r1, 2 * c + (pp >> 1)) + 8 * (pp & 1));
                 const bf16x8 vf = __builtin_shufflevector(lo, hi, 0, 1, 2, 3, 4, 5, 6, 7);
-                o4 = __builtin_amdgcn_mfma_f32_16x16x32_bf16(vf, pf[s2], o4, 0, 0, 0);
+                o4 = PG8_MFMA16(vf, pf[s2], o4);
             }
             v2u ow; ow.x = pk2(o4[0] * inv, o4[1] * inv); ow.y = pk2(o4[2] * inv, o4[3] * inv);
-            *(GAS v2u*)(Qb + qtok * NQKV + 16 * c + 4 * kq) = ow;
-        }
-        if (kq == 0) LSE[(qtok * 3 + g) * 8 + h] = (mx + __builtin_amdgcn_logf(den)) * LN2;
+            if (!dry) *(GAS v2u*)(Qb + qtok * NQKV + 16 * c + 4 * kq) = ow;
+        }
+        if (kq == 0 && !dry) LSE[(qtok * 3 + g) * 8 + h] = (mx + __builtin_amdgcn_logf(den)) * LN2;
         WG_BAR();
     }
 }
-__device__ __forceinline__ void combine_phase(const bf16* QKV, const float* LSE, bf16* ATT, int G) {
-    const size_t gt = (size_t)blockIdx.x * 512 + opaque_tid(), nthr = (size_t)G * 512;
+__device__ __forceinline__ void combine_phase(const bf16* QKV, const float* LSE, bf16* ATT, int G, int wid0) {
+    const size_t gt = (size_t)blockIdx.x * 512 + opaque_tid(wid0), nthr = (size_t)G * 512;
     for (size_t i = gt; i < (size_t)MG * 128; i += nthr) {
         const size_t t = i >> 7; const int ch = (int)(i & 127), h = ch >> 4;
         const float l0 = LSE[(t * 3 + 0) * 8 + h], l1 = LSE[(t * 3 + 1) * 8 + h], l2 = LSE[(t * 3 + 2) * 8 + h];
@@ -808,17 +814,22 @@
 #define MK_PER_PHASE 0
 #endif
 constexpr int N_PHASES = 1 + 2 * (1 + 2 + 4 + 3 + 4);
+#ifndef PROBE_SITE
+#define PROBE_SITE 0
+#endif
+#define REPS(site, cond) ((PROBE_SITE == (site) && (cond)) ? 2 : 1)
 
 __global__ void __launch_bounds__(NWAVES * 64, 2) trunk_fwd(Args args) {
     extern __shared__ __attribute__((aligned(16))) unsigned char lds_raw[];
     LAS unsigned char* lds = (LAS unsigned char*)lds_raw;
     LAS unsigned char* xl = lds + RING_BYTES;
     const int G = gridDim.x;
+    const int wid0 = __builtin_amdgcn_readfirstlane((int)threadIdx.x >> 6);
     for (int u = threadIdx.x; u < (LDS_BYTES - RING_BYTES) / 4; u += NWAVES * 64) ((LAS unsigned*)(lds + RING_BYTES))[u] = 0u;
     __syncthreads();
     const int lo = args.ph_lo, hi = args.ph_hi;
-    XcdBarrier bar; bar.bar = (unsigned*)(arg_ws() + WS_CTL); bar.x = 0; bar.st = (volatile LAS unsigned*)(lds + MISC_OFF) + 8;
-    if (hi - lo > 1) bar = xcd_barrier_post((unsigned*)(arg_ws() + WS_CTL), (volatile LAS unsigned*)(lds + MISC_OFF) + 8);
+    XcdBarrier bar; bar.wid0 = wid0; bar.bar = (unsigned*)(arg_ws() + WS_CTL); bar.x = 0; bar.st = (volatile LAS unsigned*)(lds + MISC_OFF) + 8;
+    if (hi - lo > 1) { bar = xcd_barrier_post((unsigned*)(arg_ws() + WS_CTL), (volatile LAS unsigned*)(lds + MISC_OFF) + 8); bar.wid0 = wid0; }
     int pc = 0;
 #define RUN_PH (pc >= lo && pc < hi)
 #define SEAM() do { if (pc >= lo && pc + 1 < hi) { XcdBarrier b2_ = bar; asm volatile("" : "+s"(b2_.bar), "+s"(b2_.x)); b2_.bar = (unsigned*)(GAS unsigned*)b2_.bar; xcd_barrier(b2_); } ++pc; } while (0)
@@ -826,67 +837,67 @@
 #define BIGP(T, off) ((T*)(arg_ws() + WS_BIG + (off)))
 #define XOUT(grp) (arg_out() + (size_t)(grp) * MG * D)
 #define VECP() ((const float*)(arg_ws() + WS_VEC))
-
-    if (RUN_PH) { prologue_phase(lds, G); }
+#define PH_LOCALS int grp_ = grp, layer_ = layer; asm volatile("" : "+s"(grp_), "+s"(layer_)); const int S_ = grp_ == 0 ? 2048 : 16384; (void)layer_; (void)S_
+
+    if (RUN_PH) { _Pragma("unroll 1") for (int rep = 0; rep < REPS(1, true); ++rep) prologue_phase(lds, G, wid0); }
     SEAM();
 #pragma unroll 1
     for (int grp = 0; grp < 2; ++grp) {
-        const int S = grp == 0 ? 2048 : 16384;
-        if (RUN_PH) {
-            conv_bf16(arg_in(grp), WSP(bf16, WS_XB), (size_t)MG * D / 8, (size_t)blockIdx.x * 512 + opaque_tid(), (size_t)G * 512);
-            if (grp == 0) finalize_vecs(G);
+        if (RUN_PH) { int grp_ = grp; asm volatile("" : "+s"(grp_)); _Pragma("unroll 1") for (int rep = 0; rep < REPS(2, grp_ == 0); ++rep)
+            conv_bf16(arg_in(grp_), WSP(bf16, WS_XB), (size_t)MG * D / 8, (size_t)blockIdx.x * 512 + opaque_tid(wid0), (size_t)G * 512);
+            if (grp_ == 0) finalize_vecs(G, wid0);
         }
         SEAM();
 #pragma unroll 1
         for (int layer = 0; layer < 2; ++layer) {
             if (layer == 0) {
-                if (RUN_PH) {
-                    pg8::Gemm g{WSP(bf16, WS_XB), WSP(const bf16, WS_W_IN), MG, HW, D}; pg8::StaticOrder So; So.init(MG, HW, G, (int)blockIdx.x);
-                    pg8::EpiPlain<1> E{BIGP(bf16, BIG_H), HW};
+                if (RUN_PH) { PH_LOCALS; _Pragma("unroll 1") for (int rep = 0; rep < REPS(3, grp_ == 0); ++rep) {
+                    pg8::Gemm g{WSP(bf16, WS_XB), WSP(const bf16, WS_W_IN), MG, HW, D, wid0}; pg8::StaticOrder So; So.init(MG, HW, G, (int)blockIdx.x);
+                    pg8::EpiPlain<1> E{BIGP(bf16, BIG_H), HW, wid0};
                     pg8::gemm_phase<pg8::EpiPlain<1>, pg8::StaticOrder, true, true>(lds, g, So, E);
-                }
+                } }
                 SEAM();
-                if (RUN_PH) { sgu_phase(lds, BIGP(const bf16, BIG_H), BIGP(bf16, BIG_GATED), WSP(const bf16, WS_W_S), arg_in(8), arg_in(5), arg_in(6), G); }
+                if (RUN_PH) { PH_LOCALS; _Pragma("unroll 1") for (int rep = 0; rep < REPS(4, grp_ == 0); ++rep) sgu_phase(lds, BIGP(const bf16, BIG_H), BIGP(bf16, BIG_GATED), WSP(const bf16, WS_W_S), arg_in(8), arg_in(5), arg_in(6), G, wid0); }
                 SEAM();
             } else {
-                if (RUN_PH) {
-                    pg8::Gemm g{WSP(bf16, WS_XB), WSP(const bf16, WS_W_QKV), MG, NQKV, D}; pg8::StaticOrder So; So.init(MG, NQKV, G, (int)blockIdx.x);
-                    pg8::EpiQKV E{BIGP(bf16, BIG_QKV), WSP(const float, WS_ROT), S - 1, QSCALE};
+                if (RUN_PH) { PH_LOCALS; _Pragma("unroll 1") for (int rep = 0; rep < REPS(5, grp_ == 0); ++rep) {
+                    pg8::Gemm g{WSP(bf16, WS_XB), WSP(const bf16, WS_W_QKV), MG, NQKV, D, wid0}; pg8::StaticOrder So; So.init(MG, NQKV, G, (int)blockIdx.x);
+                    pg8::EpiQKV E{BIGP(bf16, BIG_QKV), WSP(const float, WS_ROT), S_ - 1, QSCALE, wid0};
                     pg8::gemm_phase<pg8::EpiQKV, pg8::StaticOrder, true, true>(lds, g, So, E);
-                }
+                } }
                 SEAM();
-                if (RUN_PH) { attn_phase(lds, BIGP(bf16, BIG_QKV), BIGP(float, BIG_LSE), S, G); }
+                if (RUN_PH) { PH_LOCALS; _Pragma("unroll 1") for (int rep = REPS(6, grp_ == 0) - 1; rep >= 0; --rep) attn_phase(lds, BIGP(bf16, BIG_QKV), BIGP(float, BIG_LSE), S_, G, rep != 0, wid0); }
                 SEAM();
-                if (RUN_PH) { combine_phase(BIGP(const bf16, BIG_QKV), BIGP(const float, BIG_LSE), BIGP(bf16, BIG_ATT), G); }
+                if (RUN_PH) { PH_LOCALS; _Pragma("unroll 1") for (int rep = 0; rep < REPS(7, grp_ == 0); ++rep) combine_phase(BIGP(const bf16, BIG_QKV), BIGP(const float, BIG_LSE), BIGP(bf16, BIG_ATT), G, wid0); }
                 SEAM();
             }
-            if (RUN_PH) {
-                conv_bf16(arg_in(2 + grp) + (size_t)layer * MG * PLE, BIGP(bf16, BIG_PB), (size_t)MG * PLE / 8, (size_t)blockIdx.x * 512 + opaque_tid(), (size_t)G * 512);
-                pg8::Gemm g{layer == 0 ? BIGP(const bf16, BIG_GATED) : BIGP(const bf16, BIG_ATT), layer == 0 ? WSP(const bf16, WS_W_OA) : WSP(const bf16, WS_W_OB), MG, D, layer == 0 ? D : AW};
+            if (RUN_PH) { PH_LOCALS; _Pragma("unroll 1") for (int rep = 0; rep < REPS(8, grp_ == 0 && layer_ == 0); ++rep) {
+                conv_bf16(arg_in(2 + grp_) + (size_t)layer_ * MG * PLE, BIGP(bf16, BIG_PB), (size_t)MG * PLE / 8, (size_t)blockIdx.x * 512 + opaque_tid(wid0), (size_t)G * 512);
+                pg8::Gemm g{layer_ == 0 ? BIGP(const bf16, BIG_GATED) : BIGP(const bf16, BIG_ATT), layer_ == 0 ? WSP(const bf16, WS_W_OA) : WSP(const bf16, WS_W_OB), MG, D, layer_ == 0 ? D : AW, wid0};
                 pg8::StaticOrder So; So.init(MG, D, G, (int)blockIdx.x);
-                pg8::EpiY1 E{layer == 0 ? arg_in(grp) : (const float*)XOUT(grp), XOUT(grp), WSP(bf16, WS_XB), WSP(float, WS_ST1), xl, ALPHA};
+                pg8::EpiY1 E{layer_ == 0 ? arg_in(grp_) : (const float*)nullptr, WSP(const bf16, WS_XB), WSP(bf16, WS_XB), WSP(float, WS_ST1), xl, ALPHA, wid0};
                 pg8::gemm_phase<pg8::EpiY1, pg8::StaticOrder, true, true>(lds, g, So, E);
-            }
+            } }
             SEAM();
-            if (RUN_PH) {
-                { pg8::Gemm g{BIGP(const bf16, BIG_PB), WSP(const bf16, WS_W_PJ + layer * W_PJ_STRIDE), MG, D, PLE}; pg8::StaticOrder So; So.init(MG, D, G, (int)blockIdx.x);
-                  pg8::EpiPlain<0> E{BIGP(bf16, BIG_PP), D};
+            if (RUN_PH) { PH_LOCALS; _Pragma("unroll 1") for (int rep = 0; rep < REPS(9, grp_ == 0 && layer_ == 0); ++rep) {
+                { pg8::Gemm g{BIGP(const bf16, BIG_PB), WSP(const bf16, WS_W_PJ + layer_ * W_PJ_STRIDE), MG, D, PLE, wid0}; pg8::StaticOrder So; So.init(MG, D, G, (int)blockIdx.x);
+                  pg8::EpiPlain<0> E{BIGP(bf16, BIG_PP), D, wid0};
                   pg8::gemm_phase<pg8::EpiPlain<0>, pg8::StaticOrder, true, true>(lds, g, So, E); }
-                { pg8::Gemm g{WSP(const bf16, WS_XB), WSP(const bf16, WS_W_GU + layer * W_GU_STRIDE), MG, NGU, D}; pg8::StaticOrder So; So.init(MG, NGU, G, (int)blockIdx.x);
-                  pg8::EpiGU E{WSP(const float, WS_ST1), VECP() + VEC_GU + layer * VEC_GU_L, VECP() + VEC_GU + layer * VEC_GU_L + NGU, BIGP(bf16, BIG_HB), xl, LN_EPS};
+                { pg8::Gemm g{WSP(const bf16, WS_XB), WSP(const bf16, WS_W_GU + layer_ * W_GU_STRIDE), MG, NGU, D, wid0}; pg8::StaticOrder So; So.init(MG, NGU, G, (int)blockIdx.x);
+                  pg8::EpiGU E{WSP(const float, WS_ST1), VECP() + VEC_GU + layer_ * VEC_GU_L, VECP() + VEC_GU + layer_ * VEC_GU_L + NGU, BIGP(bf16, BIG_HB), xl, LN_EPS, wid0};
                   pg8::gemm_phase<pg8::EpiGU, pg8::StaticOrder, true, true>(lds, g, So, E); }
-            }
+            } }
             SEAM();
-            if (RUN_PH) {
-                pg8::Gemm g{BIGP(const bf16, BIG_HB), WSP(const bf16, WS_W_DN + layer * W_DN_STRIDE), MG, D, FF}; pg8::StaticOrder So; So.init(MG, D, G, (int)blockIdx.x);
-                pg8::EpiY2 E{XOUT(grp), BIGP(bf16, BIG_XB2), WSP(const float, WS_ST1), WSP(float, WS_ST2), arg_in(12) + layer * D, arg_in(13) + layer * D, xl, ALPHA, LN_EPS};
+            if (RUN_PH) { PH_LOCALS;
+                pg8::Gemm g{BIGP(const bf16, BIG_HB), WSP(const bf16, WS_W_DN + layer_ * W_DN_STRIDE), MG, D, FF, wid0}; pg8::StaticOrder So; So.init(MG, D, G, (int)blockIdx.x);
+                pg8::EpiY2 E{WSP(const bf16, WS_XB), BIGP(bf16, BIG_XB2), WSP(const float, WS_ST1), WSP(float, WS_ST2), arg_in(12) + layer_ * D, arg_in(13) + layer_ * D, xl, ALPHA, LN_EPS, wid0};
                 pg8::gemm_phase<pg8::EpiY2, pg8::StaticOrder, true, true>(lds, g, So, E);
             }
             SEAM();
-            if (RUN_PH) {
-                pg8::Gemm g{BIGP(const bf16, BIG_XB2), WSP(const bf16, WS_W_GT + layer * W_GT_STRIDE), MG, D, D}; pg8::StaticOrder So; So.init(MG, D, G, (int)blockIdx.x);
-                pg8::EpiPLE E{XOUT(grp), layer == 0 ? WSP(bf16, WS_XB) : (bf16*)nullptr, BIGP(const bf16, BIG_PP), WSP(const float, WS_ST2), arg_in(16) + layer * D, arg_in(17) + layer * D,
-                              VECP() + VEC_GT + layer * VEC_GT_L, VECP() + VEC_GT + layer * VEC_GT_L + D, xl, LN_EPS};
+            if (RUN_PH) { PH_LOCALS;
+                pg8::Gemm g{BIGP(const bf16, BIG_XB2), WSP(const bf16, WS_W_GT + layer_ * W_GT_STRIDE), MG, D, D, wid0}; pg8::StaticOrder So; So.init(MG, D, G, (int)blockIdx.x);
+                pg8::EpiPLE E{BIGP(const bf16, BIG_XB2), layer_ == 0 ? (float*)nullptr : XOUT(grp_), WSP(bf16, WS_XB), BIGP(const bf16, BIG_PP), WSP(const float, WS_ST2), arg_in(16) + layer_ * D, arg_in(17) + layer_ * D,
+                              VECP() + VEC_GT + layer_ * VEC_GT_L, VECP() + VEC_GT + layer_ * VEC_GT_L + D, xl, LN_EPS, wid0};
                 pg8::gemm_phase<pg8::EpiPLE, pg8::StaticOrder, true, true>(lds, g, So, E);
             }
             SEAM();
```
